# Kernel optimization log

Measured on AMD Instinct MI355X. Metric: run time of the kernel, lower is better.

Reference implementation:

```python
"""Hybrid streaming encoder trunk: one inference step for two request groups that share weights.

Per layer (DEPTH layers):
  h = RMSNorm(x) * (1 + scale1(c)) + shift1(c)
  z = h @ w_in + b_in, one combined projection whose columns are split between the mLSTM branch,
      the HGRN2 branch and the two per-channel merge gates
  mLSTM branch (8 heads x 256): causal depthwise conv (width 4) + SiLU on q/k columns, exponential
      input gate, sigmoid forget gate, running-max stabiliser, chunkwise-parallel matrix memory,
      per-head RMSNorm, sigmoid output gate, projection to D_MODEL
  HGRN2 branch (16 heads, key/forget dim 128, value dim 128): forget gate with layer-wise lower bound,
      key = 1 - forget, chunkwise gated linear recurrence, per-head RMSNorm, sigmoid output gate,
      projection to D_MODEL
  merged = sigmoid(gA) * branchA + sigmoid(gB) * branchB ; x += gate1(c) * (merged @ w_o)
  h = RMSNorm(x) * (1 + scale2(c)) + shift2(c) ; x += gate2(c) * (relu(h @ w_up)^2 @ w_down)
Final RMSNorm.

All recurrences are exact per-frame causal recurrences; chunks of CHUNK frames are only a blocking
device, so a frame reads itself and earlier frames (which is within the chunk-causal reach).

Inputs:
  x_prompt (BATCH, SEQ, D_MODEL)          first SEQ frames of BATCH new streams (positions 0..SEQ-1)
  x_sample (DEC_BATCH, DEC_SEQ, D_MODEL)  next frames of DEC_BATCH running streams (positions PAST_LEN..)
  cache_conv    (DEPTH, DEC_BATCH, CONV_W-1, 2*MA_WIDTH)   last pre-conv mLSTM q/k rows
  state_mlstm_C (DEPTH, DEC_BATCH, MA_HEADS, MA_HEAD_DIM, MA_HEAD_DIM)  stabilised matrix memory
  state_mlstm_n (DEPTH, DEC_BATCH, MA_HEADS, MA_HEAD_DIM)  stabilised normaliser
  state_mlstm_m (DEPTH, DEC_BATCH, MA_HEADS)               running-max stabiliser
  state_hgrn    (DEPTH, DEC_BATCH, HB_HEADS, HB_KEY_DIM, HB_VAL_DIM)  HGRN2 expanded state
  c_prompt (BATCH, D_MODEL), c_sample (DEC_BATCH, D_MODEL)  conditioning vectors
  weights with leading DEPTH axis (final_g is (D_MODEL,))
Returns the tuple
  (y_prompt (BATCH, SEQ, D_MODEL), y_sample (DEC_BATCH, DEC_SEQ, D_MODEL),
   conv_p (DEPTH, BATCH, CONV_W-1, 2*MA_WIDTH), C_p (DEPTH, BATCH, MA_HEADS, MA_HEAD_DIM, MA_HEAD_DIM),
   n_p (DEPTH, BATCH, MA_HEADS, MA_HEAD_DIM), m_p (DEPTH, BATCH, MA_HEADS),
   S_p (DEPTH, BATCH, HB_HEADS, HB_KEY_DIM, HB_VAL_DIM),
   conv_s, C_s, n_s, m_s, S_s  (same layouts with DEC_BATCH))
"""
import jax, jax.numpy as jnp
from jax import lax
import numpy as np

D_MODEL = 2048
BATCH = 4
SEQ = 4096
DEPTH = 4
DEC_BATCH = 8
DEC_SEQ = 16

CHUNK = 64
MA_HEADS = 8
MA_HEAD_DIM = 256
MA_WIDTH = MA_HEADS * MA_HEAD_DIM
CONV_W = 4
HB_HEADS = 16
HB_KEY_DIM = 128
HB_VAL_DIM = 128
HB_WIDTH = HB_HEADS * HB_KEY_DIM
HB_VWIDTH = HB_HEADS * HB_VAL_DIM
D_FF = 4 * D_MODEL
N_IN = 4 * MA_WIDTH + 2 * HB_WIDTH + 2 * HB_VWIDTH + 2 * D_MODEL + 2 * MA_HEADS
EPS = 1e-6
NEG = -1e30


def rmsnorm(x, g):
    xf = x.astype(jnp.float32)
    y = xf * lax.rsqrt(jnp.mean(xf * xf, axis=-1, keepdims=True) + EPS)
    return (y * g.astype(jnp.float32)).astype(x.dtype)


def head_rmsnorm(h, g):
    y = h * lax.rsqrt(jnp.mean(h * h, axis=-1, keepdims=True) + EPS)
    return y.reshape(h.shape[:2] + (-1,)) * g.astype(jnp.float32)


def to_chunks(a, L):
    B, T = a.shape[:2]
    return jnp.swapaxes(a.reshape((B, T // L, L) + a.shape[2:]), 0, 1)


def from_chunks(a):
    a = jnp.swapaxes(a, 0, 1)
    return a.reshape((a.shape[0], a.shape[1] * a.shape[2]) + a.shape[3:])


def causal_dwconv(buf, u, w, b):
    full = jnp.concatenate([buf.astype(jnp.float32), u], axis=1)
    T = u.shape[1]
    wf = w.astype(jnp.float32)
    y = b.astype(jnp.float32) + full[:, 0:T] * wf[0]
    for j in range(1, CONV_W):
        y = y + full[:, j:j + T] * wf[j]
    return y, full[:, -(CONV_W - 1):]


def mlstm_step(carry, inp):
    c_mat, n_vec, m_run = carry
    q, k, v, ig, lf = inp
    L = q.shape[1]
    mask = jnp.tril(jnp.ones((L, L), dtype=bool))
    b = jnp.swapaxes(jnp.cumsum(lf, axis=1), 1, 2)
    igt = jnp.swapaxes(ig, 1, 2)
    log_d = jnp.where(mask, b[..., :, None] - b[..., None, :] + igt[..., None, :], NEG)
    log_inter = b + m_run[..., None]
    m_t = jnp.maximum(log_inter, jnp.max(log_d, axis=-1))
    d = jnp.exp(log_d - m_t[..., None])
    w_inter = jnp.exp(log_inter - m_t)
    s = jnp.einsum('blhd,bshd->bhls', q, k) * d
    num = (jnp.einsum('bhls,bshv->blhv', s, v)
           + jnp.swapaxes(w_inter, 1, 2)[..., None] * jnp.einsum('blhd,bhdv->blhv', q, c_mat))
    qn = jnp.sum(s, axis=-1) + w_inter * jnp.einsum('blhd,bhd->bhl', q, n_vec)
    denom = jnp.maximum(jnp.abs(qn), jnp.exp(-m_t))
    h = num / jnp.swapaxes(denom, 1, 2)[..., None]
    w_last = jnp.swapaxes(d[..., -1, :], 1, 2)[..., None]
    decay = w_inter[..., -1]
    c_new = decay[..., None, None] * c_mat + jnp.einsum('bshd,bshv->bhdv', k * w_last, v)
    n_new = decay[..., None] * n_vec + jnp.sum(k * w_last, axis=1)
    return (c_new, n_new, m_t[..., -1]), h


def mlstm_scan(q, k, v, ig, lf, c0, n0, m0):
    L = min(CHUNK, q.shape[1])
    xs = (to_chunks(q, L), to_chunks(k, L), to_chunks(v, L), to_chunks(ig, L), to_chunks(lf, L))
    init = (c0.astype(jnp.float32), n0.astype(jnp.float32), m0.astype(jnp.float32))
    (c1, n1, m1), h = lax.scan(mlstm_step, init, xs)
    return from_chunks(h), c1, n1, m1


def hgrn_step(s_mat, inp):
    q, k, v, lf = inp
    L = q.shape[1]
    mask = jnp.tril(jnp.ones((L, L), dtype=bool))[:, :, None, None]
    b = jnp.cumsum(lf, axis=1)
    decay = jnp.exp(jnp.where(mask, b[:, :, None] - b[:, None, :], NEG))
    a = jnp.einsum('btshd,bshd->bhts', decay * q[:, :, None], k)
    o = jnp.einsum('bhts,bshv->bthv', a, v) + jnp.einsum('bthd,bhdv->bthv', q * jnp.exp(b), s_mat)
    b_last = b[:, -1]
    s_new = (jnp.exp(b_last)[..., None] * s_mat
             + jnp.einsum('bshd,bshv->bhdv', k * jnp.exp(b_last[:, None] - b), v))
    return s_new, o


def hgrn_scan(q, k, v, lf, s0):
    L = min(CHUNK, q.shape[1])
    xs = (to_chunks(q, L), to_chunks(k, L), to_chunks(v, L), to_chunks(lf, L))
    s1, o = lax.scan(hgrn_step, s0.astype(jnp.float32), xs)
    return from_chunks(o), s1


def mixer_block(h, conv_buf, c0, n0, m0, s0, lb, w_in, b_in, conv_w, conv_b,
                ma_norm, hb_norm, w_br_a, w_br_b, w_o):
    B, T, _ = h.shape
    dt = h.dtype
    z = (h @ w_in + b_in).astype(jnp.float32)
    cuts = [int(i) for i in np.cumsum([2 * MA_WIDTH, MA_WIDTH, MA_WIDTH, HB_WIDTH, HB_WIDTH,
                                      HB_VWIDTH, HB_VWIDTH, D_MODEL, D_MODEL, MA_HEADS])]
    qk_a, v_a, o_a, q_b, f_b, i_b, og_b, g_a, g_b, ig_a, fg_a = jnp.split(z, cuts, axis=-1)
    qk_a, new_buf = causal_dwconv(conv_buf, qk_a, conv_w, conv_b)
    q_a, k_a = jnp.split(jax.nn.silu(qk_a), 2, axis=-1)
    q_a = q_a.reshape(B, T, MA_HEADS, MA_HEAD_DIM)
    k_a = k_a.reshape(B, T, MA_HEADS, MA_HEAD_DIM) * (MA_HEAD_DIM ** -0.5)
    v_a = v_a.reshape(B, T, MA_HEADS, MA_HEAD_DIM)
    h_a, c1, n1, m1 = mlstm_scan(q_a, k_a, v_a, ig_a, jax.nn.log_sigmoid(fg_a), c0, n0, m0)
    y_a = head_rmsnorm(h_a, ma_norm) * jax.nn.sigmoid(o_a)
    lb = lb.astype(jnp.float32)
    f_gate = lb + (1.0 - lb) * jax.nn.sigmoid(f_b)
    log_f = jnp.log(f_gate)
    k_b = (1.0 - lb) * jax.nn.sigmoid(-f_b)
    q_b = jax.nn.silu(q_b)
    hshape = (B, T, HB_HEADS, HB_KEY_DIM)
    h_b, s1 = hgrn_scan(q_b.reshape(hshape), k_b.reshape(hshape),
                        i_b.reshape(B, T, HB_HEADS, HB_VAL_DIM), log_f.reshape(hshape), s0)
    y_b = head_rmsnorm(h_b, hb_norm) * jax.nn.sigmoid(og_b)
    merged = (jax.nn.sigmoid(g_a) * (y_a.astype(dt) @ w_br_a)
              + jax.nn.sigmoid(g_b) * (y_b.astype(dt) @ w_br_b))
    out = merged.astype(dt) @ w_o
    return out, new_buf, c1, n1, m1, s1


def trunk(x, c, conv_c, st_c, st_n, st_m, st_s, lb_all, ada_w, ada_b, norm1_g, norm2_g,
          w_in, b_in, conv_w, conv_b, ma_norm, hb_norm, w_br_a, w_br_b, w_o, w_up, w_down, final_g):
    cs = jax.nn.silu(c)
    bufs, cms, nvs, mrs, sms = [], [], [], [], []
    for l in range(DEPTH):
        mod = (cs @ ada_w[l] + ada_b[l])[:, None, :]
        sh1, sc1, g1, sh2, sc2, g2 = jnp.split(mod, 6, axis=-1)
        h = rmsnorm(x, norm1_g[l]) * (1 + sc1) + sh1
        out, buf, c1, n1, m1, s1 = mixer_block(h, conv_c[l], st_c[l], st_n[l], st_m[l], st_s[l], lb_all[l],
                                               w_in[l], b_in[l], conv_w[l], conv_b[l], ma_norm[l], hb_norm[l],
                                               w_br_a[l], w_br_b[l], w_o[l])
        x = x + (g1 * out).astype(x.dtype)
        h = rmsnorm(x, norm2_g[l]) * (1 + sc2) + sh2
        u = jnp.square(jax.nn.relu(h @ w_up[l]))
        x = x + (g2 * (u @ w_down[l])).astype(x.dtype)
        bufs.append(buf); cms.append(c1); nvs.append(n1); mrs.append(m1); sms.append(s1)
    y = rmsnorm(x, final_g)
    return y, jnp.stack(bufs), jnp.stack(cms), jnp.stack(nvs), jnp.stack(mrs), jnp.stack(sms)


def setup_inputs(seed: int = 0) -> dict:
    key = jax.random.key(seed)
    ks = jax.random.split(key, 32)
    f32 = jnp.float32

    def nrm(k, shape, s):
        return jax.random.normal(k, shape, f32) * s

    D = D_MODEL
    b_in = nrm(ks[13], (DEPTH, N_IN), 0.02)
    fg_off = jax.random.uniform(ks[14], (DEPTH, MA_HEADS), f32, minval=3.0, maxval=6.0)
    b_in = b_in.at[:, N_IN - MA_HEADS:].add(fg_off)
    return {
        'x_prompt': nrm(ks[0], (BATCH, SEQ, D), 1.0),
        'x_sample': nrm(ks[1], (DEC_BATCH, DEC_SEQ, D), 1.0),
        'cache_conv': nrm(ks[2], (DEPTH, DEC_BATCH, CONV_W - 1, 2 * MA_WIDTH), 1.0),
        'state_mlstm_C': nrm(ks[3], (DEPTH, DEC_BATCH, MA_HEADS, MA_HEAD_DIM, MA_HEAD_DIM), 0.1),
        'state_mlstm_n': nrm(ks[4], (DEPTH, DEC_BATCH, MA_HEADS, MA_HEAD_DIM), 0.1),
        'state_mlstm_m': nrm(ks[5], (DEPTH, DEC_BATCH, MA_HEADS), 1.0),
        'state_hgrn': nrm(ks[6], (DEPTH, DEC_BATCH, HB_HEADS, HB_KEY_DIM, HB_VAL_DIM), 0.3),
        'c_prompt': nrm(ks[7], (BATCH, D), 1.0),
        'c_sample': nrm(ks[8], (DEC_BATCH, D), 1.0),
        'ada_w': nrm(ks[9], (DEPTH, D, 6 * D), 0.5 * D ** -0.5),
        'ada_b': nrm(ks[10], (DEPTH, 6 * D), 0.02),
        'norm1_g': 1.0 + nrm(ks[11], (DEPTH, D), 0.02),
        'norm2_g': 1.0 + nrm(ks[12], (DEPTH, D), 0.02),
        'w_in': nrm(ks[15], (DEPTH, D, N_IN), D ** -0.5),
        'b_in': b_in,
        'conv_w': nrm(ks[16], (DEPTH, CONV_W, 2 * MA_WIDTH), 0.5),
        'conv_b': nrm(ks[17], (DEPTH, 2 * MA_WIDTH), 0.02),
        'ma_norm': 1.0 + nrm(ks[18], (DEPTH, MA_WIDTH), 0.02),
        'hgrn_lb_raw': nrm(ks[19], (DEPTH, HB_WIDTH), 1.0),
        'hb_norm': 1.0 + nrm(ks[20], (DEPTH, HB_VWIDTH), 0.02),
        'w_br_a': nrm(ks[21], (DEPTH, MA_WIDTH, D), MA_WIDTH ** -0.5),
        'w_br_b': nrm(ks[22], (DEPTH, HB_VWIDTH, D), HB_VWIDTH ** -0.5),
        'w_o': nrm(ks[23], (DEPTH, D, D), D ** -0.5),
        'w_up': nrm(ks[24], (DEPTH, D, D_FF), D ** -0.5),
        'w_down': nrm(ks[25], (DEPTH, D_FF, D), D_FF ** -0.5),
        'final_g': 1.0 + nrm(ks[26], (D,), 0.02),
    }


def reference(x_prompt, x_sample, cache_conv, state_mlstm_C, state_mlstm_n, state_mlstm_m, state_hgrn,
              c_prompt, c_sample, ada_w, ada_b, norm1_g, norm2_g, w_in, b_in, conv_w, conv_b, ma_norm,
              hgrn_lb_raw, hb_norm, w_br_a, w_br_b, w_o, w_up, w_down, final_g):
    lb_sm = jax.nn.softmax(hgrn_lb_raw.astype(jnp.float32), axis=0)
    lb_all = jnp.cumsum(lb_sm, axis=0) - lb_sm[0]
    weights = (ada_w, ada_b, norm1_g, norm2_g, w_in, b_in, conv_w, conv_b, ma_norm, hb_norm,
               w_br_a, w_br_b, w_o, w_up, w_down, final_g)
    bp = x_prompt.shape[0]
    f32 = jnp.float32
    z_conv = jnp.zeros((DEPTH, bp, CONV_W - 1, 2 * MA_WIDTH), f32)
    z_c = jnp.zeros((DEPTH, bp, MA_HEADS, MA_HEAD_DIM, MA_HEAD_DIM), f32)
    z_n = jnp.zeros((DEPTH, bp, MA_HEADS, MA_HEAD_DIM), f32)
    z_m = jnp.zeros((DEPTH, bp, MA_HEADS), f32)
    z_s = jnp.zeros((DEPTH, bp, HB_HEADS, HB_KEY_DIM, HB_VAL_DIM), f32)
    y_prompt, conv_p, c_p, n_p, m_p, s_p = trunk(x_prompt, c_prompt, z_conv, z_c, z_n, z_m, z_s,
                                                 lb_all, *weights)
    y_sample, conv_s, c_s, n_s, m_s, s_s = trunk(x_sample, c_sample, cache_conv, state_mlstm_C,
                                                 state_mlstm_n, state_mlstm_m, state_hgrn,
                                                 lb_all, *weights)
    return (y_prompt, y_sample, conv_p, c_p, n_p, m_p, s_p, conv_s, c_s, n_s, m_s, s_s)
```

## Files before the change

kernel.hip:

```cpp
#include <hip/hip_runtime.h>
#include <cstdio>
#include <cstdint>
#ifndef MK_PER_PHASE
#define MK_PER_PHASE 0
#endif
namespace pg8 {
#define PG8_LAS __attribute__((address_space(3)))
typedef unsigned short bf16_t;
typedef short bf16x8 __attribute__((ext_vector_type(8)));
typedef float f32x4 __attribute__((ext_vector_type(4)));
typedef unsigned u32x4 __attribute__((ext_vector_type(4)));
constexpr int BM = 256, BK = 64, HALF = 128, HTB = HALF * BK * 2  , STAGE_BYTES = 8 * HTB, NXCD = 8, WGM = 8;

__host__ __device__ __forceinline__ int lds_byte(int r, int c) { const int st = (r >> 4) * 2 + (c >> 5), rr = r & 15, cc = c & 31, ob = rr * 64 + cc * 2; return st * 1024 + (ob ^ (((ob >> 9) & 1) << 5)); }
__host__ __device__ __forceinline__ void stage_rc(int b, int& R, int& C) { const int st = b / 1024, sb = b % 1024, swz = sb ^ (((sb >> 9) & 1) << 5); R = (st >> 1) * 16 + swz / 64; C = (st & 1) * 32 + (swz % 64) / 2; }
__host__ __device__ __forceinline__ int perm32(int rho) { const int n = rho >> 4, i = rho & 15; return 8 * (i >> 2) + 4 * n + (i & 3); }

struct Unit { int pm, pn, k0, nt, half; };
struct Gemm { const bf16_t* A; const bf16_t* Bt; int M, N, K; };

struct StaticOrder {
    int nM, nN, nwg, G, c;
    __host__ __device__ void init(int M, int N, int G_, int c_) { nM = M / BM; nN = N / BM; nwg = nM * nN; G = G_; c = c_; }
    __host__ __device__ __forceinline__ bool next(int i, Unit& u) const {
        const long L = (long)i * G + c; if (L >= nwg) return false;
        int wgid = (int)L; { const int q = nwg / NXCD, r = nwg % NXCD, xcd = wgid % NXCD, off = wgid / NXCD; wgid = (xcd < r ? xcd * (q + 1) : r * (q + 1) + (xcd - r) * q) + off; }
        const int nig = WGM * nN, gid = wgid / nig, fm = gid * WGM, gsz = (nM - fm) < WGM ? (nM - fm) : WGM;
        u.pm = fm + ((wgid % nig) % gsz); u.pn = (wgid % nig) / gsz; return true;
    }
    __device__ __forceinline__ void a_ready(const Unit&) const {}
    __device__ __forceinline__ void done(const Unit&) const {}
};

struct SplitOrder {
    int nM, nN, nwg, G, c, S, ntK;
    __device__ __forceinline__ void init(int Mfull, int N, int K, int S_, int G_, int c_) { nM = Mfull / BM; nN = N / BM; nwg = nM * nN; G = G_; c = c_; S = S_; ntK = K / BK; }
    __device__ __forceinline__ bool next(int i, Unit& u) const {
        const long L = (long)i * G + c; const bool full = L < nwg; const int j = full ? 0 : (int)(L - nwg);
        if (!full && j >= nN * S) return false;
        int wgid = full ? (int)L : 0; { const int q = nwg / NXCD, r = nwg % NXCD, xcd = wgid % NXCD, off = wgid / NXCD; wgid = (xcd < r ? xcd * (q + 1) : r * (q + 1) + (xcd - r) * q) + off; }
        const int nig = WGM * nN, gid = wgid / nig, fm = gid * WGM, gsz = (nM - fm) < WGM ? (nM - fm) : WGM;
        const int pm_f = fm + ((wgid % nig) % gsz), pn_f = (wgid % nig) / gsz;
        const int nts = ntK / S;
        const int pm = full ? pm_f : nM, pn = full ? pn_f : (j % nN), k0 = full ? 0 : (j / nN) * nts, nt = full ? ntK : nts, half = full ? 0 : 1;
        u = Unit{pm, pn, k0, nt, half}; return true;
    }
    __device__ __forceinline__ void a_ready(const Unit&) const {}
    __device__ __forceinline__ void done(const Unit&) const {}
};

__device__ __forceinline__ unsigned cvt_pk_bf16(float lo, float hi) { unsigned r; asm volatile("v_cvt_pk_bf16_f32 %0, %1, %2" : "=v"(r) : "v"(lo), "v"(hi)); return r; }
typedef float f32x2 __attribute__((ext_vector_type(2)));
template <class Epi, class Sched, bool ALIGN_EPI = false, bool SP2 = false>
__device__ __forceinline__ void gemm_phase(PG8_LAS unsigned char* lds, const Gemm g, const Sched& S, const Epi& E) {
    int tid_ = threadIdx.x; asm volatile("" : "+v"(tid_));
    const int tid = tid_, wid = __builtin_amdgcn_readfirstlane(tid >> 6), lane = tid & 63, wr = wid >> 2, wc = wid & 3, fr = lane & 15, fq = lane >> 4;
    const int K = g.K;
    unsigned voffA[2], voffB[2];
#pragma unroll
    for (int i = 0; i < 2; ++i) { int R, C; stage_rc(tid * 16 + i * 8192, R, C); const int Rb = Epi::PERM ? ((R & ~31) + perm32(R & 31)) : R;
        voffA[i] = (unsigned)(R * K + C) * 2u; voffB[i] = (unsigned)(Rb * K + C) * 2u; }
    const size_t kstep = (size_t)(BK * 2);
    const size_t hstep = (size_t)HALF * K * 2;
    const size_t tstep = 2 * hstep;
    const unsigned ldsw = (unsigned)wid * 1024u;
    const int aoff = lds_byte(wr * 64 + fr, fq * 8), boff = lds_byte(wc * 32 + fr, fq * 8);
#define PG8_SA(b, h) (((b) * 2 + (h)) * HTB)
#define PG8_SB(b, h) ((4 + (b) * 2 + (h)) * HTB)
#define PG8_STAGE(bufoff, gbase, voff) do { _Pragma("unroll") for (int _i = 0; _i < 2; ++_i) \
        __builtin_amdgcn_global_load_lds((const unsigned*)((const char*)(gbase) + (voff)[_i]), (PG8_LAS unsigned*)(lds + (bufoff) + ldsw + _i * 8192), 16, 0, 0); } while (0)
#define PG8_LDA(dst, b, h) do { _Pragma("unroll") for (int m = 0; m < 4; ++m) _Pragma("unroll") for (int k = 0; k < 2; ++k) dst[m][k] = *(const PG8_LAS bf16x8*)(lds + PG8_SA(b, h) + aoff + m * 2048 + k * 1024); } while (0)
#define PG8_LDB(dst, b, h) do { _Pragma("unroll") for (int n = 0; n < 2; ++n) _Pragma("unroll") for (int k = 0; k < 2; ++k) dst[n][k] = *(const PG8_LAS bf16x8*)(lds + PG8_SB(b, h) + boff + n * 2048 + k * 1024); } while (0)
#define PG8_MMA(ai, bj, At, Bt) do { __builtin_amdgcn_s_setprio(1); _Pragma("unroll") for (int m = 0; m < 4; ++m) _Pragma("unroll") for (int n = 0; n < 2; ++n) _Pragma("unroll") for (int k = 0; k < 2; ++k) \
        acc[ai][bj][m][n] = __builtin_amdgcn_mfma_f32_16x16x32_bf16(Bt[n][k], At[m][k], acc[ai][bj][m][n], 0, 0, 0); __builtin_amdgcn_s_setprio(0); } while (0)
#define PG8_WAIT_V(n) asm volatile("s_waitcnt vmcnt(" #n ")" ::: "memory")
#define PG8_WAIT_L(n) asm volatile("s_waitcnt lgkmcnt(" #n ")" ::: "memory")
#define PG8_BAR __builtin_amdgcn_s_barrier()
#define PG8_SCHED __builtin_amdgcn_sched_barrier(0)
    Unit cur, nxt; int ui = 0;
    if (!S.next(0, cur)) return;
    f32x4 acc[2][2][4][2];
#pragma unroll
    for (int a = 0; a < 2; ++a)
#pragma unroll
        for (int b = 0; b < 2; ++b)
#pragma unroll
            for (int m = 0; m < 4; ++m)
#pragma unroll
                for (int n = 0; n < 2; ++n) acc[a][b][m][n] = (f32x4){0.f, 0.f, 0.f, 0.f};
    bf16x8 At[4][2], B0[2][2], B1[2][2];
    const char* cA = (const char*)g.A + (size_t)cur.pm * tstep + (size_t)cur.k0 * kstep; const char* cB = (const char*)g.Bt + (size_t)cur.pn * tstep + (size_t)cur.k0 * kstep;
    S.a_ready(cur);
    if constexpr (SP2) {
        PG8_STAGE(PG8_SB(0, 0), cB, voffB); PG8_STAGE(PG8_SB(0, 1), cB + hstep, voffB); PG8_STAGE(PG8_SA(0, 0), cA, voffA); PG8_STAGE(PG8_SA(0, 1), cA + hstep, voffA);
        if (wr == 1) PG8_BAR;
        PG8_WAIT_V(2); PG8_BAR;
        PG8_STAGE(PG8_SB(1, 0), cB + kstep, voffB); PG8_STAGE(PG8_SA(1, 0), cA + kstep, voffA); PG8_STAGE(PG8_SB(1, 1), cB + hstep + kstep, voffB);
        PG8_WAIT_V(6); PG8_BAR;
    } else {
        PG8_STAGE(PG8_SB(0, 0), cB, voffB); PG8_STAGE(PG8_SA(0, 0), cA, voffA); PG8_STAGE(PG8_SB(0, 1), cB + hstep, voffB); PG8_STAGE(PG8_SA(0, 1), cA + hstep, voffA);
        if (wr == 1) PG8_BAR;
        PG8_WAIT_V(4); PG8_BAR;
        PG8_STAGE(PG8_SB(1, 0), cB + kstep, voffB); PG8_STAGE(PG8_SA(1, 0), cA + kstep, voffA); PG8_STAGE(PG8_SB(1, 1), cB + hstep + kstep, voffB);
        PG8_WAIT_V(6); PG8_BAR;
    }
    for (;;) {
        const bool has_next = S.next(ui + 1, nxt);
        const char* nA = has_next ? (const char*)g.A + (size_t)nxt.pm * tstep + (size_t)nxt.k0 * kstep : cA; const char* nB = has_next ? (const char*)g.Bt + (size_t)nxt.pn * tstep + (size_t)nxt.k0 * kstep : cB;
        const int nt = cur.nt; const bool fullrows = (cur.half == 0);
        for (int t = 0; t < nt; t += 2) {
            const bool last = (t == nt - 2);
            const char* a1 = cA + (size_t)(t + 1) * kstep;
            const char* a2 = last ? nA : cA + (size_t)(t + 2) * kstep; const char* b2 = last ? nB : cB + (size_t)(t + 2) * kstep;
            const char* a3 = a2 + kstep; const char* b3 = b2 + kstep;
            if (last && has_next) S.a_ready(nxt);
            if constexpr (SP2) {
            PG8_LDB(B0, 0, 0); PG8_LDB(B1, 0, 1); PG8_SCHED; PG8_LDA(At, 0, 0); PG8_STAGE(PG8_SA(1, 1), a1 + hstep, voffA);
            PG8_WAIT_V(8); PG8_WAIT_L(0); PG8_BAR; PG8_MMA(0, 0, At, B0); PG8_MMA(0, 1, At, B1); PG8_BAR; PG8_SCHED;
            PG8_LDA(At, 0, 1); PG8_STAGE(PG8_SB(0, 0), b2, voffB); PG8_STAGE(PG8_SB(0, 1), b2 + hstep, voffB); PG8_STAGE(PG8_SA(0, 0), a2, voffA);
            PG8_WAIT_V(8); PG8_WAIT_L(0); PG8_BAR; if (fullrows) { PG8_MMA(1, 0, At, B0); PG8_MMA(1, 1, At, B1); } PG8_BAR; PG8_SCHED;
            PG8_LDB(B0, 1, 0); PG8_LDB(B1, 1, 1); PG8_SCHED; PG8_LDA(At, 1, 0); PG8_STAGE(PG8_SA(0, 1), a2 + hstep, voffA);
            PG8_WAIT_V(8); PG8_WAIT_L(0); PG8_BAR; PG8_MMA(0, 0, At, B0); PG8_MMA(0, 1, At, B1); PG8_BAR; PG8_SCHED;
            PG8_LDA(At, 1, 1); PG8_STAGE(PG8_SB(1, 0), b3, voffB); PG8_STAGE(PG8_SB(1, 1), b3 + hstep, voffB); PG8_STAGE(PG8_SA(1, 0), a3, voffA);
            PG8_WAIT_V(8); PG8_WAIT_L(0); PG8_BAR; if (fullrows) { PG8_MMA(1, 0, At, B0); PG8_MMA(1, 1, At, B1); } PG8_BAR; PG8_SCHED;
            } else {
            PG8_LDB(B0, 0, 0); PG8_SCHED; PG8_LDA(At, 0, 0); PG8_STAGE(PG8_SA(1, 1), a1 + hstep, voffA);
            PG8_WAIT_L(8); PG8_BAR; PG8_WAIT_L(0); PG8_MMA(0, 0, At, B0); PG8_BAR; PG8_SCHED;
            PG8_LDB(B1, 0, 1); PG8_STAGE(PG8_SB(0, 0), b2, voffB);
            PG8_BAR; PG8_WAIT_L(0); PG8_MMA(0, 1, At, B1); PG8_BAR;
            PG8_LDA(At, 0, 1); PG8_STAGE(PG8_SA(0, 0), a2, voffA);
            PG8_BAR; PG8_WAIT_L(0); if (fullrows) PG8_MMA(1, 0, At, B0); PG8_BAR; PG8_SCHED;
            PG8_STAGE(PG8_SB(0, 1), b2 + hstep, voffB);
            PG8_WAIT_V(6); PG8_BAR; if (fullrows) PG8_MMA(1, 1, At, B1); PG8_BAR;
            PG8_LDB(B0, 1, 0); PG8_SCHED; PG8_LDA(At, 1, 0); PG8_STAGE(PG8_SA(0, 1), a2 + hstep, voffA);
            PG8_WAIT_L(8); PG8_BAR; PG8_WAIT_L(0); PG8_MMA(0, 0, At, B0); PG8_BAR; PG8_SCHED;
            PG8_LDB(B1, 1, 1); PG8_STAGE(PG8_SB(1, 0), b3, voffB);
            PG8_BAR; PG8_WAIT_L(0); PG8_MMA(0, 1, At, B1); PG8_BAR;
            PG8_LDA(At, 1, 1); PG8_STAGE(PG8_SA(1, 0), a3, voffA);
            PG8_BAR; PG8_WAIT_L(0); if (fullrows) PG8_MMA(1, 0, At, B0); PG8_BAR; PG8_SCHED;
            PG8_STAGE(PG8_SB(1, 1), b3 + hstep, voffB);
            PG8_WAIT_V(6); PG8_BAR; if (fullrows) PG8_MMA(1, 1, At, B1); PG8_BAR;
            }
        }
        if constexpr (ALIGN_EPI) { if (wr == 0) PG8_BAR; }
        if constexpr (!Epi::AFTER_DRAIN) { E(acc, cur, wr, wc, fr, fq); S.done(cur); }
        if (!has_next) break;
#pragma unroll
        for (int a = 0; a < 2; ++a)
#pragma unroll
            for (int b = 0; b < 2; ++b)
#pragma unroll
                for (int m = 0; m < 4; ++m)
#pragma unroll
                    for (int n = 0; n < 2; ++n) acc[a][b][m][n] = (f32x4){0.f, 0.f, 0.f, 0.f};
        cur = nxt; cA = nA; cB = nB; ++ui;
        if constexpr (ALIGN_EPI) { if (wr == 1) PG8_BAR; }
    }
    PG8_WAIT_V(0);
    if constexpr (!ALIGN_EPI) { if (wr == 0) PG8_BAR; }
    PG8_BAR;
    if constexpr (Epi::AFTER_DRAIN) { E.fused(acc, cur, wr, wc, fr, fq, lds, wid, lane); S.done(cur); }
#undef PG8_SA
#undef PG8_SB
#undef PG8_STAGE
#undef PG8_LDA
#undef PG8_LDB
#undef PG8_MMA
#undef PG8_WAIT_V
#undef PG8_WAIT_L
#undef PG8_BAR
#undef PG8_SCHED
}
}

constexpr int D = 2048, NB = 4, SEQ = 4096, DEPTH = 4, NSB = 8, SSEQ = 16;
constexpr int MPR = NB * SEQ;
constexpr int MS = NSB * SSEQ;
constexpr int M = MPR + MS;
constexpr int MP = 16640;
constexpr int NIN = 20496, NINP = 20736;
constexpr int DFF = 8192;
constexpr int ZQK = 0, ZVA = 4096, ZOA = 6144, ZQB = 8192, ZFB = 10240, ZIB = 12288, ZOGB = 14336, ZGA = 16384, ZGB = 18432, ZGT = 20480;
constexpr int MODW = 6 * D;
constexpr float EPS = 1e-6f;
constexpr int NCHUNKS = NB * (SEQ / 64) + NSB;

__device__ __forceinline__ int row_batch(int r) { int b = r < MPR ? (r >> 12) : 4 + ((r - MPR) >> 4); return b > 11 ? 11 : b; }
__device__ __forceinline__ float bf2f(unsigned short b) { return __uint_as_float(((unsigned)b) << 16); }
__device__ __forceinline__ float sigm(float x) { return __builtin_amdgcn_rcpf(1.0f + __expf(-x)); }

namespace pg8 {
__device__ __forceinline__ void unpack8(const u32x4 w, float (&f)[8]) {
    f[0] = __uint_as_float(w.x << 16); f[1] = __uint_as_float(w.x & 0xffff0000u); f[2] = __uint_as_float(w.y << 16); f[3] = __uint_as_float(w.y & 0xffff0000u);
    f[4] = __uint_as_float(w.z << 16); f[5] = __uint_as_float(w.z & 0xffff0000u); f[6] = __uint_as_float(w.w << 16); f[7] = __uint_as_float(w.w & 0xffff0000u);
}
struct EpiZ {
    static constexpr bool PERM = true, AFTER_DRAIN = false;
    bf16_t* Z; const float* bias; float* G;
    __device__ __forceinline__ void operator()(const f32x4 (&acc)[2][2][4][2], const Unit& u, int wr, int wc, int fr, int fq) const {
        const int row0 = u.pm * BM + wr * 64 + fr, col0 = u.pn * BM + wc * 32 + 8 * fq;
        const bool gates = (u.pn == 80) && (wc == 0) && (fq < 2);
#pragma unroll
        for (int bj = 0; bj < 2; ++bj) {
            const f32x4 b0 = *(const f32x4*)(bias + col0 + bj * HALF), b1 = *(const f32x4*)(bias + col0 + bj * HALF + 4);
#pragma unroll
            for (int ai = 0; ai < 2; ++ai)
#pragma unroll
                for (int m = 0; m < 4; ++m) { const int row = row0 + ai * HALF + m * 16; bf16_t* rowp = Z + (size_t)row * NINP + col0;
                    const f32x4 v0 = acc[ai][bj][m][0] + b0, v1 = acc[ai][bj][m][1] + b1;
                    u32x4 w; w.x = cvt_pk_bf16(v0[0], v0[1]); w.y = cvt_pk_bf16(v0[2], v0[3]); w.z = cvt_pk_bf16(v1[0], v1[1]); w.w = cvt_pk_bf16(v1[2], v1[3]);
                    *(u32x4*)(rowp + bj * HALF) = w;
                    if (bj == 0 && gates) { float* gp = G + (size_t)row * 16 + 8 * fq; *(f32x4*)gp = v0; *(f32x4*)(gp + 4) = v1; } }
        }
    }
};
struct EpiGateTmp {
    static constexpr bool PERM = true, AFTER_DRAIN = false;
    const bf16_t* Zg; float* T;
    __device__ __forceinline__ void operator()(const f32x4 (&acc)[2][2][4][2], const Unit& u, int wr, int wc, int fr, int fq) const {
        const int row0 = u.pm * BM + wr * 64 + fr, col0 = u.pn * BM + wc * 32 + 8 * fq;
#pragma unroll
        for (int ai = 0; ai < 2; ++ai)
#pragma unroll
            for (int m = 0; m < 4; ++m) { const int row = row0 + ai * HALF + m * 16;
#pragma unroll
                for (int bj = 0; bj < 2; ++bj) { const int c = col0 + bj * HALF; float gz[8]; unpack8(*(const u32x4*)(Zg + (size_t)row * NINP + c), gz);
                    f32x4 v0 = acc[ai][bj][m][0], v1 = acc[ai][bj][m][1];
#pragma unroll
                    for (int j = 0; j < 4; ++j) { v0[j] *= sigm(gz[j]); v1[j] *= sigm(gz[4 + j]); }
                    float* tp = T + (size_t)row * D + c; *(f32x4*)tp = v0; *(f32x4*)(tp + 4) = v1; } }
    }
};
struct EpiMerge {
    static constexpr bool PERM = true, AFTER_DRAIN = false;
    const bf16_t* Zg; const float* T; bf16_t* O;
    __device__ __forceinline__ void operator()(const f32x4 (&acc)[2][2][4][2], const Unit& u, int wr, int wc, int fr, int fq) const {
        const int row0 = u.pm * BM + wr * 64 + fr, col0 = u.pn * BM + wc * 32 + 8 * fq;
#pragma unroll
        for (int ai = 0; ai < 2; ++ai)
#pragma unroll
            for (int m = 0; m < 4; ++m) { const int row = row0 + ai * HALF + m * 16;
#pragma unroll
                for (int bj = 0; bj < 2; ++bj) { const int c = col0 + bj * HALF; float gz[8]; unpack8(*(const u32x4*)(Zg + (size_t)row * NINP + c), gz);
                    const float* tp = T + (size_t)row * D + c; f32x4 v0 = *(const f32x4*)tp, v1 = *(const f32x4*)(tp + 4);
#pragma unroll
                    for (int j = 0; j < 4; ++j) { v0[j] += acc[ai][bj][m][0][j] * sigm(gz[j]); v1[j] += acc[ai][bj][m][1][j] * sigm(gz[4 + j]); }
                    u32x4 w; w.x = cvt_pk_bf16(v0[0], v0[1]); w.y = cvt_pk_bf16(v0[2], v0[3]); w.z = cvt_pk_bf16(v1[0], v1[1]); w.w = cvt_pk_bf16(v1[2], v1[3]);
                    *(u32x4*)(O + (size_t)row * D + c) = w; } }
    }
};
struct EpiResid {
    static constexpr bool PERM = false, AFTER_DRAIN = false;
    float* X; const float* gate;
    __device__ __forceinline__ void operator()(const f32x4 (&acc)[2][2][4][2], const Unit& u, int wr, int wc, int fr, int fq) const {
        const int row0 = u.pm * BM + wr * 64 + fr, col0 = u.pn * BM + wc * 32 + 4 * fq;
#pragma unroll
        for (int ai = 0; ai < 2; ++ai)
#pragma unroll
            for (int m = 0; m < 4; ++m) { const int row = row0 + ai * HALF + m * 16; const float* gp = gate + (size_t)row_batch(row) * MODW + col0; float* xp = X + (size_t)row * D + col0;
#pragma unroll
                for (int bj = 0; bj < 2; ++bj)
#pragma unroll
                    for (int n = 0; n < 2; ++n) { const int o = bj * HALF + n * 16; const f32x4 gv = *(const f32x4*)(gp + o);
                        if (!u.half) { const f32x4 xv = *(const f32x4*)(xp + o); *(f32x4*)(xp + o) = xv + gv * acc[ai][bj][m][n]; }
                        else if (ai == 0) { const f32x4 d = gv * acc[ai][bj][m][n];
#pragma unroll
                            for (int e = 0; e < 4; ++e) __hip_atomic_fetch_add(xp + o + e, d[e], __ATOMIC_RELAXED, __HIP_MEMORY_SCOPE_AGENT); } }
                asm volatile("" ::: "memory"); }
    }
};
struct EpiRelu2 {
    static constexpr bool PERM = true, AFTER_DRAIN = false;
    bf16_t* O; int ldc;
    __device__ __forceinline__ void operator()(const f32x4 (&acc)[2][2][4][2], const Unit& u, int wr, int wc, int fr, int fq) const {
        const int row0 = u.pm * BM + wr * 64 + fr, col0 = u.pn * BM + wc * 32 + 8 * fq;
#pragma unroll
        for (int ai = 0; ai < 2; ++ai)
#pragma unroll
            for (int m = 0; m < 4; ++m) { bf16_t* rowp = O + (size_t)(row0 + ai * HALF + m * 16) * ldc + col0;
#pragma unroll
                for (int bj = 0; bj < 2; ++bj) { f32x4 v0 = acc[ai][bj][m][0], v1 = acc[ai][bj][m][1];
#pragma unroll
                    for (int j = 0; j < 4; ++j) { const float a = fmaxf(v0[j], 0.f), b = fmaxf(v1[j], 0.f); v0[j] = a * a; v1[j] = b * b; }
                    u32x4 w; w.x = cvt_pk_bf16(v0[0], v0[1]); w.y = cvt_pk_bf16(v0[2], v0[3]); w.z = cvt_pk_bf16(v1[0], v1[1]); w.w = cvt_pk_bf16(v1[2], v1[3]);
                    *(u32x4*)(rowp + bj * HALF) = w; } }
    }
};
}

constexpr size_t MiB = 1u << 20;
constexpr size_t WS_CTL = 0, CTL_ZERO_BYTES = 1 * MiB;
constexpr size_t WS_MOD = 1 * MiB;
constexpr size_t WS_LB = 4 * MiB;
constexpr size_t WS_BIN = 4 * MiB + 65536;
constexpr size_t WS_E1 = 5 * MiB, WS_E2 = 8 * MiB;
constexpr size_t WS_G = 11 * MiB;
constexpr size_t WS_W = 16 * MiB;
constexpr size_t W_WIN = 0, W_WBA = 81 * MiB, W_WBB = 89 * MiB, W_WO = 97 * MiB, W_WUP = 105 * MiB, W_WDN = 137 * MiB, W_LAYER = 169 * MiB;
constexpr size_t WS_X = 692 * MiB;
constexpr size_t WS_H = 822 * MiB;
constexpr size_t WS_Z = 887 * MiB;
constexpr size_t WS_QA = 1546 * MiB;
constexpr size_t WS_KA = 1611 * MiB;
constexpr size_t WS_QB = 1676 * MiB;
constexpr size_t WS_KB = 1741 * MiB;
constexpr size_t WS_HA = 1806 * MiB;
constexpr size_t WS_HB = 1936 * MiB;
constexpr size_t WS_GP = 2066 * MiB;
constexpr size_t WS_END = 2072 * MiB;
static_assert((size_t)NINP * D * 2 <= 81 * MiB && (size_t)MP * NINP * 2 <= (WS_QA - WS_Z) && (size_t)MP * D * 2 == 65 * MiB && WS_W + 4 * W_LAYER <= WS_X, "ws map");
constexpr int CW_BAR = 4096;

constexpr size_t O_YP = 0, O_YS = O_YP + (size_t)MPR * D, O_CONVP = O_YS + (size_t)MS * D, O_CP = O_CONVP + (size_t)DEPTH * NB * 3 * 4096,
    O_NP = O_CP + (size_t)DEPTH * NB * 8 * 65536, O_MP = O_NP + (size_t)DEPTH * NB * 8 * 256, O_SP = O_MP + (size_t)DEPTH * NB * 8,
    O_CONVS = O_SP + (size_t)DEPTH * NB * 16 * 16384, O_CS = O_CONVS + (size_t)DEPTH * NSB * 3 * 4096, O_NS = O_CS + (size_t)DEPTH * NSB * 8 * 65536,
    O_MS = O_NS + (size_t)DEPTH * NSB * 8 * 256, O_SS = O_MS + (size_t)DEPTH * NSB * 8, O_END = O_SS + (size_t)DEPTH * NSB * 16 * 16384;

constexpr int RING_OFF = 0, RING_BYTES = 131072;
constexpr int LDS_BYTES = 155648;
constexpr int MISC_OFF = LDS_BYTES - 256;
constexpr int SC_Q = 0, SC_K = 33792, SC_VT = 67584, SC_VW = 79104, SC_CT = 90624, SC_P = 132864, SC_H = 142080, SC_END = 151296;
constexpr int LQB = 528;
constexpr int LVB = 144;
constexpr int HS_Q = 0, HS_K = 17408, HS_VT = 34816, HS_ST = 44032, HS_P = 61440, HS_H = 70656;
constexpr int LHB = 272;
static_assert(SC_END <= MISC_OFF, "LDS map");

#define GAS __attribute__((address_space(1)))
#define LAS __attribute__((address_space(3)))
#define DI __device__ __forceinline__
typedef unsigned short bf16;
typedef float f32x4 __attribute__((ext_vector_type(4)));
typedef unsigned u32x2 __attribute__((ext_vector_type(2)));
typedef unsigned u32x4 __attribute__((ext_vector_type(4)));
typedef short bf16x8 __attribute__((ext_vector_type(8)));
typedef GAS unsigned gu32;
#define RLX_AGENT __ATOMIC_RELAXED, __HIP_MEMORY_SCOPE_AGENT
#define LDS_WAIT() asm volatile("s_waitcnt lgkmcnt(0)" ::: "memory")
#define VM_WAIT() asm volatile("s_waitcnt vmcnt(0)" ::: "memory")
DI unsigned f2bf(float f) { unsigned u = __float_as_uint(f); return (u + 0x7fffu + ((u >> 16) & 1u)) >> 16; }
DI unsigned pk2(float lo, float hi) { return f2bf(lo) | (f2bf(hi) << 16); }
DI float wave_sum(float v) {
#pragma unroll
    for (int o = 1; o < 64; o <<= 1) v += __shfl_xor(v, o);
    return v;
}
DI unsigned cvtpk(float lo, float hi) { unsigned r; asm volatile("v_cvt_pk_bf16_f32 %0, %1, %2" : "=v"(r) : "v"(lo), "v"(hi)); return r; }
DI float logsig(float x) { return fminf(x, 0.f) - __logf(1.0f + __expf(-fabsf(x))); }
#define XB_TMO      128
#define XB_XCNT(j)  (256  + 64 * (j))
#define XB_XSUB(j)  (1280 + 64 * (j))
#define XB_XGEN(j)  (2304 + 64 * (j))
#define XB_TOP      3328
#define XB_TOPGEN   3392
#define XCD_BAR_WORDS 3456
#define XB_SPIN_CAP (1u << 18)

__device__ __forceinline__ unsigned xb_ld(unsigned* p)              { return __hip_atomic_load(p, __ATOMIC_RELAXED, __HIP_MEMORY_SCOPE_AGENT); }
__device__ __forceinline__ unsigned xb_add(unsigned* p, unsigned v) { return __hip_atomic_fetch_add(p, v, __ATOMIC_RELAXED, __HIP_MEMORY_SCOPE_AGENT); }
__device__ __forceinline__ unsigned xb_xcc_id() { return (unsigned)__builtin_amdgcn_s_getreg((3 << 11) | 20) & 0xFu; }
#define XB_SPIN(cond, bar) do { unsigned _sp = 0; while (cond) { __builtin_amdgcn_s_sleep(1); \
    if ((++_sp & 255u) == 0u) { if (xb_ld(&(bar)[XB_TMO])) break; if (_sp > XB_SPIN_CAP) { atomicAdd(&(bar)[XB_TMO], 1u); break; } } } } while (0)

__device__ __forceinline__ bool xb_tid0() { int t = threadIdx.x; asm volatile("" : "+v"(t)); return t == 0; }
struct XcdBarrier {
    unsigned* bar; unsigned x;
    volatile LAS unsigned* st;
};

__device__ __forceinline__ XcdBarrier xcd_barrier_post(unsigned* bar, volatile LAS unsigned* st) {
    XcdBarrier b; b.bar = bar; b.x = xb_xcc_id(); b.st = st;
    if (xb_tid0()) (void)xb_add(&bar[XB_XCNT(b.x)], 1u);
    return b;
}
__device__ __forceinline__ void xcd_barrier_complete(unsigned* bar, unsigned x, unsigned& nloc, unsigned& nx) {
    const unsigned G = gridDim.x * gridDim.y * gridDim.z;
    unsigned sum, cnt, mine, sp = 0u;
    for (;;) {
        sum = 0u; cnt = 0u; mine = 0u;
#pragma unroll
        for (unsigned j = 0; j < 16; ++j) { const unsigned c = xb_ld(&bar[XB_XCNT(j)]); sum += c; cnt += (c > 0u) ? 1u : 0u; mine = (j == x) ? c : mine; }
        if (sum == G) break;
        __builtin_amdgcn_s_sleep(1);
        if ((++sp & 255u) == 0u) { if (xb_ld(&bar[XB_TMO])) break; if (sp > XB_SPIN_CAP) { atomicAdd(&bar[XB_TMO], 1u); break; } }
    }
    nloc = mine > 0u ? mine : 1u; nx = cnt > 0u ? cnt : 1u;
}

__device__ __forceinline__ void xcd_barrier(const XcdBarrier& b) {
    asm volatile("s_waitcnt vmcnt(0)" ::: "memory");
    __syncthreads();
    if (xb_tid0()) {
        unsigned* bar = b.bar;
        __builtin_amdgcn_s_waitcnt(0);
        unsigned nloc = b.st[0], nx = b.st[1];
        if (nloc == 0u) { xcd_barrier_complete(bar, b.x, nloc, nx); b.st[0] = nloc; b.st[1] = nx; }
        const unsigned old = xb_add(&bar[XB_XSUB(b.x)], 1u);
        const unsigned gen = old / nloc;
        if (old + 1u == (gen + 1u) * nloc) {
            __builtin_amdgcn_fence(__ATOMIC_RELEASE, "agent");
            asm volatile("s_waitcnt vmcnt(0)" ::: "memory");
            const unsigned og = xb_add(&bar[XB_TOP], 1u);
            const unsigned tg = og / nx;
            if (og + 1u == (tg + 1u) * nx) xb_add(&bar[XB_TOPGEN], 1u);
            else XB_SPIN(xb_ld(&bar[XB_TOPGEN]) == tg, bar);
            __builtin_amdgcn_fence(__ATOMIC_ACQUIRE, "agent");
            xb_add(&bar[XB_XGEN(b.x)], 1u);
            asm volatile("s_waitcnt vmcnt(0)" ::: "memory");
        } else {
            XB_SPIN(xb_ld(&bar[XB_XGEN(b.x)]) == gen, bar);
            __builtin_amdgcn_fence(__ATOMIC_ACQUIRE, "agent");
            asm volatile("s_waitcnt vmcnt(0)" ::: "memory");
        }
    }
    __syncthreads();
}

struct Ctx { LAS unsigned char* lds; unsigned char* ws; const float* const* in; float* out; int tid, lane, wave, G, bid; };

DI void p0_transpose_item(const float* W, int K, int Nsrc, int Npad, bf16* WT, LAS float* scr, int item, int lane) {
    const int nblk = Npad / 64, kb = item / nblk, nb = item % nblk, k0 = 64 * kb, n0 = 64 * nb;
    const int nq = lane & 15, kr = lane >> 4; const int n = n0 + 4 * nq; const bool ok = n < Nsrc;
    f32x4 v[16];
#pragma unroll
    for (int i = 0; i < 16; ++i) v[i] = ok ? *(const GAS f32x4*)(W + (size_t)(k0 + 4 * i + kr) * Nsrc + n) : (f32x4){0.f, 0.f, 0.f, 0.f};
#pragma unroll
    for (int i = 0; i < 16; ++i) { LAS float* s = scr + (4 * i + kr) * 65 + 4 * nq; s[0] = v[i].x; s[1] = v[i].y; s[2] = v[i].z; s[3] = v[i].w; }
    LDS_WAIT(); asm volatile("" ::: "memory");
#pragma unroll
    for (int j = 0; j < 8; ++j) { const int pr = lane + 64 * j, nn = pr >> 3, c = pr & 7; const LAS float* s = scr + (8 * c) * 65 + nn;
        u32x4 o; o.x = pk2(s[0 * 65], s[1 * 65]); o.y = pk2(s[2 * 65], s[3 * 65]); o.z = pk2(s[4 * 65], s[5 * 65]); o.w = pk2(s[6 * 65], s[7 * 65]);
        *(GAS u32x4*)(WT + (size_t)(n0 + nn) * K + k0 + 8 * c) = o; }
    LDS_WAIT(); asm volatile("" ::: "memory");
}

DI void p0_prologue(const Ctx& F) {
    const float* const* in = F.in;
    const int gw = F.bid * 8 + F.wave, NGW = F.G * 8;
    const int gt = F.bid * 512 + F.tid, NGT = F.G * 512;
    {
        LAS float* scr = (LAS float*)(F.lds + F.wave * 16640);
        constexpr int I0 = 32 * (NINP / 64), I1 = 32 * 32, I4 = 32 * 128, I5 = 128 * 32, IL = I0 + 3 * I1 + I4 + I5;
        for (int it = gw; it < DEPTH * IL; it += NGW) {
            const int l = it / IL; int r = it % IL;
            unsigned char* wl = F.ws + WS_W + (size_t)l * W_LAYER;
            if (r < I0) { p0_transpose_item(in[13] + (size_t)l * D * NIN, D, NIN, NINP, (bf16*)(wl + W_WIN), scr, r, F.lane); continue; } r -= I0;
            if (r < I1) { p0_transpose_item(in[20] + (size_t)l * D * D, D, D, D, (bf16*)(wl + W_WBA), scr, r, F.lane); continue; } r -= I1;
            if (r < I1) { p0_transpose_item(in[21] + (size_t)l * D * D, D, D, D, (bf16*)(wl + W_WBB), scr, r, F.lane); continue; } r -= I1;
            if (r < I1) { p0_transpose_item(in[22] + (size_t)l * D * D, D, D, D, (bf16*)(wl + W_WO), scr, r, F.lane); continue; } r -= I1;
            if (r < I4) { p0_transpose_item(in[23] + (size_t)l * D * DFF, D, DFF, DFF, (bf16*)(wl + W_WUP), scr, r, F.lane); continue; } r -= I4;
            p0_transpose_item(in[24] + (size_t)l * DFF * D, DFF, D, D, (bf16*)(wl + W_WDN), scr, r, F.lane);
        }
    }
    __syncthreads();
    {
        LAS float* csT = (LAS float*)F.lds;
        LAS float* red = (LAS float*)(F.lds + 98304);
        for (int i = F.tid; i < 12 * D; i += 512) { const int r = i / D, k = i % D; const float c = r < 4 ? in[7][r * D + k] : in[8][(r - 4) * D + k]; csT[k * 12 + r] = c * sigm(c); }
        __syncthreads();
        float* MOD = (float*)(F.ws + WS_MOD);
        for (int u = F.bid; u < DEPTH * (MODW / 64); u += F.G) {
            const int l = u / (MODW / 64), j = (u % (MODW / 64)) * 64 + F.lane;
            const float* wp = in[9] + (size_t)l * D * MODW + (size_t)(256 * F.wave) * MODW + j;
            float acc[12];
#pragma unroll
            for (int r = 0; r < 12; ++r) acc[r] = 0.f;
#pragma unroll 32
            for (int k = 0; k < 256; ++k) { const float w = wp[(size_t)k * MODW]; const LAS f32x4* cp = (const LAS f32x4*)(csT + (256 * F.wave + k) * 12);
                const f32x4 c0 = cp[0], c1 = cp[1], c2 = cp[2];
                acc[0] += c0[0] * w; acc[1] += c0[1] * w; acc[2] += c0[2] * w; acc[3] += c0[3] * w; acc[4] += c1[0] * w; acc[5] += c1[1] * w; acc[6] += c1[2] * w; acc[7] += c1[3] * w;
                acc[8] += c2[0] * w; acc[9] += c2[1] * w; acc[10] += c2[2] * w; acc[11] += c2[3] * w; }
#pragma unroll
            for (int r = 0; r < 12; ++r) red[(F.wave * 12 + r) * 64 + F.lane] = acc[r];
            __syncthreads();
            for (int i = F.tid; i < 12 * 64; i += 512) { const int r = i / 64, c = i % 64; float s = 0.f;
#pragma unroll
                for (int w = 0; w < 8; ++w) s += red[(w * 12 + r) * 64 + c];
                const int jj = (u % (MODW / 64)) * 64 + c; MOD[((size_t)l * 12 + r) * MODW + jj] = s + in[10][(size_t)l * MODW + jj]; }
            __syncthreads();
        }
    }
    {
        f32x4* X4 = (f32x4*)(F.ws + WS_X); const f32x4* xp = (const f32x4*)in[0]; const f32x4* xs = (const f32x4*)in[1];
        const size_t n_p = (size_t)MPR * D / 4, n_s = (size_t)MS * D / 4, n_all = (size_t)MP * D / 4;
        for (size_t i = gt; i < n_all; i += NGT) X4[i] = i < n_p ? xp[i] : (i < n_p + n_s ? xs[i - n_p] : (f32x4){0.f, 0.f, 0.f, 0.f});
        const size_t pad0 = (size_t)M * D * 2 / 16, pad1 = (size_t)MP * D * 2 / 16;
        u32x4* h4 = (u32x4*)(F.ws + WS_H); u32x4* a4 = (u32x4*)(F.ws + WS_QA); u32x4* b4 = (u32x4*)(F.ws + WS_KA);
        for (size_t i = pad0 + gt; i < pad1; i += NGT) { const u32x4 z = {0u, 0u, 0u, 0u}; h4[i] = z; a4[i] = z; b4[i] = z; }
    }
    {
        float* LB = (float*)(F.ws + WS_LB);
        for (int d = gt; d < 2048; d += NGT) { float r[4], mx = -1e30f;
#pragma unroll
            for (int l = 0; l < 4; ++l) { r[l] = in[18][l * 2048 + d]; mx = fmaxf(mx, r[l]); }
            float e[4], s = 0.f;
#pragma unroll
            for (int l = 0; l < 4; ++l) { e[l] = __expf(r[l] - mx); s += e[l]; }
            const float inv = 1.0f / s; float cum = 0.f;
#pragma unroll
            for (int l = 0; l < 4; ++l) { if (l > 0) cum += e[l] * inv; LB[l * 2048 + d] = cum; } }
        float* BIN = (float*)(F.ws + WS_BIN);
        for (int i = gt; i < DEPTH * NINP; i += NGT) { const int l = i / NINP, c = i % NINP; BIN[i] = c < NIN ? in[14][(size_t)l * NIN + c] : 0.f; }
    }
}

DI void norm_phase(const Ctx& F, const float* gain, const float* modl  , int sh_off, int sc_off) {
    const int gw = F.bid * 8 + F.wave, NGW = F.G * 8;
    const float* X = (const float*)(F.ws + WS_X); bf16* H = (bf16*)(F.ws + WS_H);
    for (int row = gw; row < M; row += NGW) {
        const GAS f32x4* xr = (const GAS f32x4*)(X + (size_t)row * D) + F.lane;
        f32x4 v[8]; float ss = 0.f;
#pragma unroll
        for (int j = 0; j < 8; ++j) { v[j] = xr[64 * j]; ss += (v[j].x * v[j].x + v[j].y * v[j].y) + (v[j].z * v[j].z + v[j].w * v[j].w); }
        const float rs = rsqrtf(wave_sum(ss) * (1.0f / D) + EPS);
        const float* mb = modl + (size_t)row_batch(row) * MODW;
        GAS u32x2* o8 = (GAS u32x2*)(H + (size_t)row * D) + F.lane;
#pragma unroll
        for (int j = 0; j < 8; ++j) { const int c = 4 * F.lane + 256 * j; const f32x4 g = *(const f32x4*)(gain + c), sc = *(const f32x4*)(mb + sc_off + c), sh = *(const f32x4*)(mb + sh_off + c);
            const f32x4 y = (v[j] * rs) * g * (sc + 1.0f) + sh; u32x2 w; w.x = pk2(y.x, y.y); w.y = pk2(y.z, y.w); o8[64 * j] = w; }
    }
}
DI void final_norm_phase(const Ctx& F) {
    const int gw = F.bid * 8 + F.wave, NGW = F.G * 8;
    const float* X = (const float*)(F.ws + WS_X); const float* gain = F.in[25];
    for (int row = gw; row < M; row += NGW) {
        const GAS f32x4* xr = (const GAS f32x4*)(X + (size_t)row * D) + F.lane;
        f32x4 v[8]; float ss = 0.f;
#pragma unroll
        for (int j = 0; j < 8; ++j) { v[j] = xr[64 * j]; ss += (v[j].x * v[j].x + v[j].y * v[j].y) + (v[j].z * v[j].z + v[j].w * v[j].w); }
        const float rs = rsqrtf(wave_sum(ss) * (1.0f / D) + EPS);
        GAS f32x4* o = (GAS f32x4*)(F.out + (size_t)row * D) + F.lane;
#pragma unroll
        for (int j = 0; j < 8; ++j) { const f32x4 g = *(const f32x4*)(gain + 4 * F.lane + 256 * j); o[64 * j] = (v[j] * rs) * g; }
    }
}

DI void prep_phase(const Ctx& F, int l) {
    const bf16* Z = (const bf16*)(F.ws + WS_Z);
    bf16* QA = (bf16*)(F.ws + WS_QA); bf16* KA = (bf16*)(F.ws + WS_KA); bf16* QB = (bf16*)(F.ws + WS_QB); bf16* KB = (bf16*)(F.ws + WS_KB);
    float* E1 = (float*)(F.ws + WS_E1); float* E2 = (float*)(F.ws + WS_E2);
    const float* LB = (const float*)(F.ws + WS_LB) + l * 2048;
    constexpr int NGC = 12, NCONV = M / 16, NHG = NCHUNKS * 8;
    const float* G = (const float*)(F.ws + WS_G); float* GP = (float*)(F.ws + WS_GP);
    const bool chainblk = F.bid < NGC && F.G > 2 * NGC;
    const int it_step = F.G > 2 * NGC ? (chainblk ? NGC + NCONV + NHG : F.G - NGC) : F.G;
    for (int it0 = F.bid; it0 < NGC + NCONV + NHG; it0 += it_step) {
        if (it0 < NGC) {
            const int chain = it0 * 8 + F.wave, lane = F.lane;
            const bool sample = chain >= 32; const int cc = sample ? chain - 32 : chain, b = cc >> 3, h = cc & 7;
            const int row0 = sample ? MPR + b * SSEQ : b * SEQ, nchunk = sample ? 1 : SEQ / 64, Tv = sample ? SSEQ : 64;
            float m_prev = sample ? F.in[5][((size_t)l * NSB + b) * 8 + h] : 0.f;
            for (int c = 0; c < nchunk; ++c) {
                const int r0 = row0 + 64 * c;
                const float igv = lane < Tv ? G[(size_t)(r0 + lane) * 16 + h] : -1e30f; const float lfv = lane < Tv ? logsig(G[(size_t)(r0 + lane) * 16 + 8 + h]) : 0.f;
                float bc = lfv;
#pragma unroll
                for (int o = 1; o < 64; o <<= 1) { const float y = __shfl_up(bc, o); if (lane >= o) bc += y; }
                float gm = igv - bc;
#pragma unroll
                for (int o = 1; o < 64; o <<= 1) { const float y = __shfl_up(gm, o); if (lane >= o) gm = fmaxf(gm, y); }
                const float mt = bc + fmaxf(gm, m_prev);
                const float winter = __expf(bc + m_prev - mt), enm = __expf(-mt);
                const float m_last = __shfl(mt, 63), b_last = __shfl(bc, 63);
                const float wlast = __expf(b_last - bc + igv - m_last);
                if (lane < Tv) { float* gp = GP + ((size_t)(r0 + lane) * 8 + h) * 8; *(f32x4*)gp = (f32x4){bc - mt, igv - bc, winter, enm}; *(f32x4*)(gp + 4) = (f32x4){wlast, mt, 0.f, 0.f}; }
                m_prev = m_last;
            }
            continue;
        }
        const int it = it0 - NGC;
        if (it < NCONV) {
            const int r0 = it * 16, c0 = 8 * F.tid; const bool sample = r0 >= MPR;
            const int t0 = sample ? 0 : (r0 & (SEQ - 1)); const int bs = sample ? (r0 - MPR) >> 4 : (r0 >> 12);
            float w[4][8], cb[8];
#pragma unroll
            for (int j = 0; j < 4; ++j) { const f32x4 a = *(const f32x4*)(F.in[15] + ((size_t)l * 4 + j) * 4096 + c0), b = *(const f32x4*)(F.in[15] + ((size_t)l * 4 + j) * 4096 + c0 + 4);
                w[j][0] = a.x; w[j][1] = a.y; w[j][2] = a.z; w[j][3] = a.w; w[j][4] = b.x; w[j][5] = b.y; w[j][6] = b.z; w[j][7] = b.w; }
            { const f32x4 a = *(const f32x4*)(F.in[16] + (size_t)l * 4096 + c0), b = *(const f32x4*)(F.in[16] + (size_t)l * 4096 + c0 + 4);
                cb[0] = a.x; cb[1] = a.y; cb[2] = a.z; cb[3] = a.w; cb[4] = b.x; cb[5] = b.y; cb[6] = b.z; cb[7] = b.w; }
            float z0[8], z1[8], z2[8];
            if (t0 == 0) {
                if (sample) { const float* cc = F.in[2] + (((size_t)l * NSB + bs) * 3) * 4096 + c0;
#pragma unroll
                    for (int e = 0; e < 8; ++e) { z0[e] = cc[e]; z1[e] = cc[4096 + e]; z2[e] = cc[8192 + e]; } }
                else {
#pragma unroll
                    for (int e = 0; e < 8; ++e) { z0[e] = 0.f; z1[e] = 0.f; z2[e] = 0.f; } }
            } else {
                pg8::unpack8(*(const u32x4*)(Z + (size_t)(r0 - 3) * NINP + c0), z0); pg8::unpack8(*(const u32x4*)(Z + (size_t)(r0 - 2) * NINP + c0), z1); pg8::unpack8(*(const u32x4*)(Z + (size_t)(r0 - 1) * NINP + c0), z2);
            }
            const bool last = sample || (t0 + 16 == SEQ);
            float* cout = F.out + (sample ? O_CONVS + (((size_t)l * NSB + bs) * 3) * 4096 : O_CONVP + (((size_t)l * NB + bs) * 3) * 4096) + c0;
#pragma unroll
            for (int rr = 0; rr < 16; ++rr) {
                float z3[8]; pg8::unpack8(*(const u32x4*)(Z + (size_t)(r0 + rr) * NINP + c0), z3);
                float y[8];
#pragma unroll
                for (int e = 0; e < 8; ++e) { const float a = cb[e] + w[0][e] * z0[e] + w[1][e] * z1[e] + w[2][e] * z2[e] + w[3][e] * z3[e]; y[e] = a * sigm(a); }
                if (c0 < 2048) { u32x4 o; o.x = pk2(y[0], y[1]); o.y = pk2(y[2], y[3]); o.z = pk2(y[4], y[5]); o.w = pk2(y[6], y[7]); *(u32x4*)(QA + (size_t)(r0 + rr) * D + c0) = o; }
                else { u32x4 o; o.x = pk2(y[0] * 0.0625f, y[1] * 0.0625f); o.y = pk2(y[2] * 0.0625f, y[3] * 0.0625f); o.z = pk2(y[4] * 0.0625f, y[5] * 0.0625f); o.w = pk2(y[6] * 0.0625f, y[7] * 0.0625f);
                    *(u32x4*)(KA + (size_t)(r0 + rr) * D + (c0 - 2048)) = o; }
                if (last && rr >= 13) { float* cp = cout + (size_t)(rr - 13) * 4096; *(f32x4*)cp = (f32x4){z3[0], z3[1], z3[2], z3[3]}; *(f32x4*)(cp + 4) = (f32x4){z3[4], z3[5], z3[6], z3[7]}; }
#pragma unroll
                for (int e = 0; e < 8; ++e) { z0[e] = z1[e]; z1[e] = z2[e]; z2[e] = z3[e]; }
            }
        } else {
            const int hi = it - NCONV, ci = hi >> 3, cbase = (hi & 7) * 256, d = F.tid & 255, hf = F.tid >> 8;
            const bool sample = ci >= NB * 64; const int r0 = sample ? MPR + (ci - NB * 64) * 16 : ci * 64; const int Tv = sample ? 16 : 64;
            LAS unsigned char* FBs = F.lds; LAS unsigned char* QBs = F.lds + 32768; LAS float* xch = (LAS float*)(F.lds + 65536);
#pragma unroll
            for (int i = 0; i < 4; ++i) { const int idx = F.tid + 512 * i, rr = idx >> 5, sg = idx & 31;
                if (rr < Tv) { *(LAS u32x4*)(FBs + rr * 512 + sg * 16) = *(const GAS u32x4*)(Z + (size_t)(r0 + rr) * NINP + ZFB + cbase + 8 * sg);
                               *(LAS u32x4*)(QBs + rr * 512 + sg * 16) = *(const GAS u32x4*)(Z + (size_t)(r0 + rr) * NINP + ZQB + cbase + 8 * sg); } }
            __syncthreads();
            const float lb = LB[cbase + d], oml = 1.0f - lb;
            float bc[32]; float run = 0.f;
#pragma unroll
            for (int i = 0; i < 32; ++i) { const int t = 32 * hf + i;
                if (t < Tv) { const float fb = fminf(fmaxf(bf2f(*(const LAS unsigned short*)(FBs + t * 512 + d * 2)), -30.f), 30.f); const float f = lb + oml * __builtin_amdgcn_rcpf(1.0f + __expf(-fb)); run += fmaxf(__logf(f), -60.0f); }
                bc[i] = run; }
            if (hf == 0) xch[d] = run;
            __syncthreads();
            const float base = hf ? xch[d] : 0.f; const float bR = hf ? base : run;
            if (hf) { E1[(size_t)ci * 2048 + cbase + d] = __expf(bR); E2[(size_t)ci * 2048 + cbase + d] = __expf(run); }
#pragma unroll
            for (int i = 0; i < 32; ++i) { const int t = 32 * hf + i;
                if (t < Tv) { const float fb = fminf(fmaxf(bf2f(*(const LAS unsigned short*)(FBs + t * 512 + d * 2)), -30.f), 30.f), qv = bf2f(*(const LAS unsigned short*)(QBs + t * 512 + d * 2));
                    const float e = __expf(-fb), s = __builtin_amdgcn_rcpf(1.0f + e), bt = base + bc[i];
                    const float q = qv * sigm(qv) * __expf(bt - bR), k = oml * e * s * __expf(bR - bt);
                    *(LAS unsigned short*)(QBs + t * 512 + d * 2) = (unsigned short)f2bf(q); *(LAS unsigned short*)(FBs + t * 512 + d * 2) = (unsigned short)f2bf(k); } }
            __syncthreads();
#pragma unroll
            for (int i = 0; i < 4; ++i) { const int idx = F.tid + 512 * i, rr = idx >> 5, sg = idx & 31;
                if (rr < Tv) { *(GAS u32x4*)(QB + (size_t)(r0 + rr) * D + cbase + 8 * sg) = *(const LAS u32x4*)(QBs + rr * 512 + sg * 16);
                               *(GAS u32x4*)(KB + (size_t)(r0 + rr) * D + cbase + 8 * sg) = *(const LAS u32x4*)(FBs + rr * 512 + sg * 16); } }
            __syncthreads();
        }
    }
}

DI void headnorm_phase(const Ctx& F, int l) {
    const int gw = F.bid * 8 + F.wave, NGW = F.G * 8;
    const bf16* Z = (const bf16*)(F.ws + WS_Z); const bf16* HA = (const bf16*)(F.ws + WS_HA); const bf16* HB = (const bf16*)(F.ws + WS_HB);
    bf16* YA = (bf16*)(F.ws + WS_QA); bf16* YB = (bf16*)(F.ws + WS_KA);
    const float* ga = F.in[17] + (size_t)l * 2048; const float* gb = F.in[19] + (size_t)l * 2048;
    for (int row = gw; row < M; row += NGW) {
        u32x4 ha[4], hb[4], oa[4], ob[4];
#pragma unroll
        for (int j = 0; j < 4; ++j) { const int c = 512 * j + 8 * F.lane;
            ha[j] = *(const GAS u32x4*)(HA + (size_t)row * D + c); hb[j] = *(const GAS u32x4*)(HB + (size_t)row * D + c);
            oa[j] = *(const GAS u32x4*)(Z + (size_t)row * NINP + ZOA + c); ob[j] = *(const GAS u32x4*)(Z + (size_t)row * NINP + ZOGB + c); }
#pragma unroll
        for (int j = 0; j < 4; ++j) { const int c = 512 * j + 8 * F.lane;
            { float hv[8], ov[8]; pg8::unpack8(ha[j], hv); pg8::unpack8(oa[j], ov); float ss = 0.f;
#pragma unroll
              for (int e = 0; e < 8; ++e) ss += hv[e] * hv[e];
#pragma unroll
              for (int o = 1; o < 32; o <<= 1) ss += __shfl_xor(ss, o);
              const float rs = rsqrtf(ss * (1.0f / 256.0f) + EPS); const f32x4 g0 = *(const f32x4*)(ga + c), g1 = *(const f32x4*)(ga + c + 4); float y[8];
#pragma unroll
              for (int e = 0; e < 8; ++e) y[e] = hv[e] * rs * (e < 4 ? g0[e] : g1[e - 4]) * sigm(ov[e]);
              u32x4 w; w.x = pk2(y[0], y[1]); w.y = pk2(y[2], y[3]); w.z = pk2(y[4], y[5]); w.w = pk2(y[6], y[7]); *(GAS u32x4*)(YA + (size_t)row * D + c) = w; }
            { float hv[8], ov[8]; pg8::unpack8(hb[j], hv); pg8::unpack8(ob[j], ov); float ss = 0.f;
#pragma unroll
              for (int e = 0; e < 8; ++e) ss += hv[e] * hv[e];
#pragma unroll
              for (int o = 1; o < 16; o <<= 1) ss += __shfl_xor(ss, o);
              const float rs = rsqrtf(ss * (1.0f / 128.0f) + EPS); const f32x4 g0 = *(const f32x4*)(gb + c), g1 = *(const f32x4*)(gb + c + 4); float y[8];
#pragma unroll
              for (int e = 0; e < 8; ++e) y[e] = hv[e] * rs * (e < 4 ? g0[e] : g1[e - 4]) * sigm(ov[e]);
              u32x4 w; w.x = pk2(y[0], y[1]); w.y = pk2(y[2], y[3]); w.z = pk2(y[4], y[5]); w.w = pk2(y[6], y[7]); *(GAS u32x4*)(YB + (size_t)row * D + c) = w; }
        }
    }
}

DI bf16x8 frag(const LAS unsigned char* base, int row, int ldb, int kbyte) { return *(const LAS bf16x8*)(base + row * ldb + kbyte); }
DI bf16x8 frag_t(const LAS unsigned char* base, int k0, int ldb, int col) {
    const LAS unsigned short* p = (const LAS unsigned short*)(base + k0 * ldb + col * 2); bf16x8 r;
#pragma unroll
    for (int j = 0; j < 8; ++j) r[j] = (short)p[j * (ldb / 2)];
    return r;
}
#define LBAR() do { asm volatile("s_waitcnt lgkmcnt(0)" ::: "memory"); __builtin_amdgcn_s_barrier(); asm volatile("" ::: "memory"); } while (0)
#define MFMA16(a, b, c) __builtin_amdgcn_mfma_f32_16x16x32_bf16((a), (b), (c), 0, 0, 0)

DI void mlstm_unit(LAS unsigned char* lds, const bf16* QA, const bf16* KA, const bf16* Z, const float* GP, bf16* HA,
                   int row0, int nchunk, int Tv, int h, int vs, const float* C0, const float* n0, const float* m0p, float* Cout, float* nout, float* mout) {
    int tid_ = threadIdx.x; asm volatile("" : "+v"(tid_));
    const int tid = tid_, lane = tid & 63, W = __builtin_amdgcn_readfirstlane(tid >> 6), g = lane >> 4, li = lane & 15;
    LAS unsigned char* Qs = lds + SC_Q; LAS unsigned char* Ks = lds + SC_K; LAS unsigned char* VT = lds + SC_VT; LAS unsigned char* VW = lds + SC_VW;
    LAS unsigned char* CTs = lds + SC_CT; LAS unsigned char* Ps = lds + SC_P; LAS unsigned char* Hs = lds + SC_H;
    f32x4 cacc[2][5];
#pragma unroll
    for (int di = 0; di < 2; ++di)
#pragma unroll
        for (int vi = 0; vi < 5; ++vi)
#pragma unroll
            for (int r = 0; r < 4; ++r) { const int d = 16 * (2 * W + di) + 4 * g + r; float v = 0.f;
                if (C0) { if (vi < 4) v = C0[(size_t)d * 256 + 64 * vs + 16 * vi + li]; else if (li == 0) v = n0[d]; }
                cacc[di][vi][r] = v; }
    float m_prev = m0p ? *m0p : 0.f;
    for (int i = tid; i < 16 * 72; i += 512) { const int rr = 64 + i / 72, cc = i % 72;
        *(LAS unsigned short*)(VT + rr * LVB + cc * 2) = (rr == 64 && cc < 64) ? (unsigned short)0x3F80 : (unsigned short)0; *(LAS unsigned short*)(VW + rr * LVB + cc * 2) = 0; }
    u32x4 pq[4], pk[4], pv; f32x4 pg0, pg1;
#define ML_PREFETCH(c) do { const int r0_ = row0 + 64 * (c); \
        _Pragma("unroll") for (int i = 0; i < 4; ++i) { const int idx = tid + 512 * i, rr = idx >> 5, sg = idx & 31; \
            if (rr < Tv) { pq[i] = *(const GAS u32x4*)(QA + (size_t)(r0_ + rr) * D + 256 * h + 8 * sg); pk[i] = *(const GAS u32x4*)(KA + (size_t)(r0_ + rr) * D + 256 * h + 8 * sg); } \
            else { pq[i] = (u32x4){0u, 0u, 0u, 0u}; pk[i] = (u32x4){0u, 0u, 0u, 0u}; } } \
        { const int rr = tid >> 3, sg = tid & 7; pv = rr < Tv ? *(const GAS u32x4*)(Z + (size_t)(r0_ + rr) * NINP + ZVA + 256 * h + 64 * vs + 8 * sg) : (u32x4){0u, 0u, 0u, 0u}; } \
        if (lane < Tv) { const float* gp_ = GP + ((size_t)(r0_ + lane) * 8 + h) * 8; pg0 = *(const GAS f32x4*)gp_; pg1 = *(const GAS f32x4*)(gp_ + 4); } \
        else { pg0 = (f32x4){0.f, -1e30f, 0.f, 1.f}; pg1 = (f32x4){0.f, 0.f, 0.f, 0.f}; } } while (0)
    ML_PREFETCH(0);
    for (int c = 0; c < nchunk; ++c) {
        const int r0 = row0 + 64 * c;
        const float gx = pg0[0], gy = pg0[1], winter = pg0[2], enm = pg0[3], wlast = pg1[0];
        const float m_last = __shfl(pg1[1], Tv - 1), decay = __shfl(winter, Tv - 1);
#pragma unroll
        for (int i = 0; i < 4; ++i) { const int idx = tid + 512 * i, rr = idx >> 5, sg = idx & 31; *(LAS u32x4*)(Qs + rr * LQB + sg * 16) = pq[i]; *(LAS u32x4*)(Ks + rr * LQB + sg * 16) = pk[i]; }
        { const int rr = tid >> 3, sg = tid & 7; const float wl = __shfl(wlast, rr); float vv[8]; pg8::unpack8(pv, vv);
#pragma unroll
          for (int j = 0; j < 8; j += 2) { const unsigned raw = (j == 0 ? pv.x : j == 2 ? pv.y : j == 4 ? pv.z : pv.w), sc = cvtpk(vv[j] * wl, vv[j + 1] * wl);
            *(LAS unsigned short*)(VT + (8 * sg + j) * LVB + rr * 2) = (unsigned short)(raw & 0xffffu); *(LAS unsigned short*)(VT + (8 * sg + j + 1) * LVB + rr * 2) = (unsigned short)(raw >> 16);
            *(LAS unsigned short*)(VW + (8 * sg + j) * LVB + rr * 2) = (unsigned short)(sc & 0xffffu); *(LAS unsigned short*)(VW + (8 * sg + j + 1) * LVB + rr * 2) = (unsigned short)(sc >> 16); } }
        if (W == 0) *(LAS unsigned short*)(VW + 64 * LVB + lane * 2) = (unsigned short)(cvtpk(wlast, wlast) & 0xffffu);
#pragma unroll
        for (int di = 0; di < 2; ++di)
#pragma unroll
            for (int vi = 0; vi < 5; ++vi) { u32x2 w; w.x = cvtpk(cacc[di][vi][0], cacc[di][vi][1]); w.y = cvtpk(cacc[di][vi][2], cacc[di][vi][3]);
                *(LAS u32x2*)(CTs + (16 * vi + li) * LQB + (16 * (2 * W + di) + 4 * g) * 2) = w; }
        LBAR();
        if (c + 1 < nchunk) ML_PREFETCH(c + 1);
        {
            const int tt = W & 3, sh = W >> 2;
            f32x4 sacc[2] = {{0.f, 0.f, 0.f, 0.f}, {0.f, 0.f, 0.f, 0.f}};
#pragma unroll
            for (int kk = 0; kk < 8; ++kk) { const bf16x8 bq = frag(Qs, 16 * tt + li, LQB, 64 * kk + 16 * g);
#pragma unroll
                for (int i = 0; i < 2; ++i) { const bf16x8 ak = frag(Ks, 16 * (2 * sh + i) + li, LQB, 64 * kk + 16 * g); sacc[i] = MFMA16(ak, bq, sacc[i]); } }
            const int t = 16 * tt + li; const float xt = __shfl(gx, t);
#pragma unroll
            for (int i = 0; i < 2; ++i) { float p[4];
#pragma unroll
                for (int r = 0; r < 4; ++r) { const int s = 16 * (2 * sh + i) + 4 * g + r; const float ys = __shfl(gy, s);
                    p[r] = (s <= t) ? sacc[i][r] * __expf(xt + ys) : 0.f; }
                u32x2 w; w.x = cvtpk(p[0], p[1]); w.y = cvtpk(p[2], p[3]); *(LAS u32x2*)(Ps + t * LVB + (16 * (2 * sh + i) + 4 * g) * 2) = w; }
        }
        LBAR();
        {
            const int tt = W & 3, vh = W >> 2; const int vt0 = 2 * vh, vt1 = 2 * vh + 1;
            f32x4 a1[3], a2[3];
#pragma unroll
            for (int i = 0; i < 3; ++i) { a1[i] = (f32x4){0.f, 0.f, 0.f, 0.f}; a2[i] = (f32x4){0.f, 0.f, 0.f, 0.f}; }
#pragma unroll
            for (int kk = 0; kk < 2; ++kk) { const bf16x8 ap = frag(Ps, 16 * tt + li, LVB, 64 * kk + 16 * g);
                a1[0] = MFMA16(ap, frag(VT, 16 * vt0 + li, LVB, 64 * kk + 16 * g), a1[0]); a1[1] = MFMA16(ap, frag(VT, 16 * vt1 + li, LVB, 64 * kk + 16 * g), a1[1]);
                a1[2] = MFMA16(ap, frag(VT, 64 + li, LVB, 64 * kk + 16 * g), a1[2]); }
#pragma unroll
            for (int kk = 0; kk < 8; ++kk) { const bf16x8 aq = frag(Qs, 16 * tt + li, LQB, 64 * kk + 16 * g);
                a2[0] = MFMA16(aq, frag(CTs, 16 * vt0 + li, LQB, 64 * kk + 16 * g), a2[0]); a2[1] = MFMA16(aq, frag(CTs, 16 * vt1 + li, LQB, 64 * kk + 16 * g), a2[1]);
                a2[2] = MFMA16(aq, frag(CTs, 64 + li, LQB, 64 * kk + 16 * g), a2[2]); }
#pragma unroll
            for (int r = 0; r < 4; ++r) { const int t = 16 * tt + 4 * g + r; const float wi = __shfl(winter, t), en = __shfl(enm, t);
                const float o2 = a1[2][r] + wi * a2[2][r]; const float qn = __shfl(o2, lane & 48); const float inv = __builtin_amdgcn_rcpf(fmaxf(fabsf(qn), en));
                const unsigned hw = cvtpk((a1[0][r] + wi * a2[0][r]) * inv, (a1[1][r] + wi * a2[1][r]) * inv);
                *(LAS unsigned short*)(Hs + t * LVB + (16 * vt0 + li) * 2) = (unsigned short)(hw & 0xffffu); *(LAS unsigned short*)(Hs + t * LVB + (16 * vt1 + li) * 2) = (unsigned short)(hw >> 16); }
        }
#pragma unroll
        for (int di = 0; di < 2; ++di)
#pragma unroll
            for (int vi = 0; vi < 5; ++vi) cacc[di][vi] = cacc[di][vi] * decay;
#pragma unroll
        for (int kk = 0; kk < 2; ++kk) { bf16x8 ak[2];
#pragma unroll
            for (int di = 0; di < 2; ++di) ak[di] = frag_t(Ks, 32 * kk + 8 * g, LQB, 16 * (2 * W + di) + li);
#pragma unroll
            for (int vi = 0; vi < 5; ++vi) { const bf16x8 bv = frag(VW, 16 * vi + li, LVB, 64 * kk + 16 * g);
#pragma unroll
                for (int di = 0; di < 2; ++di) cacc[di][vi] = MFMA16(ak[di], bv, cacc[di][vi]); } }
        m_prev = m_last;
        LBAR();
        { const int rr = tid >> 3, sg = tid & 7; if (rr < Tv) *(GAS u32x4*)(HA + (size_t)(r0 + rr) * D + 256 * h + 64 * vs + 8 * sg) = *(const LAS u32x4*)(Hs + rr * LVB + sg * 16); }
    }
#undef ML_PREFETCH
#pragma unroll
    for (int di = 0; di < 2; ++di)
#pragma unroll
        for (int r = 0; r < 4; ++r) { const int d = 16 * (2 * W + di) + 4 * g + r;
#pragma unroll
            for (int vi = 0; vi < 4; ++vi) Cout[(size_t)d * 256 + 64 * vs + 16 * vi + li] = cacc[di][vi][r];
            if (vs == 0 && li == 0) nout[d] = cacc[di][4][r]; }
    if (vs == 0 && tid == 0) *mout = m_prev;
}

DI void hgrn_unit(LAS unsigned char* lds, const bf16* QB, const bf16* KB, const bf16* Z, const float* E1, const float* E2, bf16* HB,
                  int row0, int nchunk, int Tv, int h, int vs, int ci0, const float* S0, float* Sout) {
    int tid_ = threadIdx.x; asm volatile("" : "+v"(tid_));
    const int tid = tid_, lane = tid & 63, W = __builtin_amdgcn_readfirstlane(tid >> 6), g = lane >> 4, li = lane & 15;
    LAS unsigned char* Qs = lds + HS_Q; LAS unsigned char* Ks = lds + HS_K; LAS unsigned char* VT = lds + HS_VT; LAS unsigned char* STs = lds + HS_ST; LAS unsigned char* Ps = lds + HS_P; LAS unsigned char* Hs = lds + HS_H;
    f32x4 sacc[4];
#pragma unroll
    for (int vi = 0; vi < 4; ++vi)
#pragma unroll
        for (int r = 0; r < 4; ++r) sacc[vi][r] = S0 ? S0[(size_t)(16 * W + 4 * g + r) * 128 + 64 * vs + 16 * vi + li] : 0.f;
    u32x4 pq[2], pk[2], pv; f32x4 pe1, pe2;
#define HG_PREFETCH(c) do { const int r0_ = row0 + 64 * (c); \
        _Pragma("unroll") for (int i = 0; i < 2; ++i) { const int idx = tid + 512 * i, rr = idx >> 4, sg = idx & 15; \
            if (rr < Tv) { pq[i] = *(const GAS u32x4*)(QB + (size_t)(r0_ + rr) * D + 128 * h + 8 * sg); pk[i] = *(const GAS u32x4*)(KB + (size_t)(r0_ + rr) * D + 128 * h + 8 * sg); } \
            else { pq[i] = (u32x4){0u, 0u, 0u, 0u}; pk[i] = (u32x4){0u, 0u, 0u, 0u}; } } \
        { const int rr = tid >> 3, sg = tid & 7; pv = rr < Tv ? *(const GAS u32x4*)(Z + (size_t)(r0_ + rr) * NINP + ZIB + 128 * h + 64 * vs + 8 * sg) : (u32x4){0u, 0u, 0u, 0u}; } \
        pe1 = *(const GAS f32x4*)(E1 + (size_t)(ci0 + (c)) * 2048 + 128 * h + 16 * W + 4 * g); pe2 = *(const GAS f32x4*)(E2 + (size_t)(ci0 + (c)) * 2048 + 128 * h + 16 * W + 4 * g); } while (0)
    HG_PREFETCH(0);
    for (int c = 0; c < nchunk; ++c) {
        const int r0 = row0 + 64 * c;
        const f32x4 e2 = pe2;
        f32x4 smid[4];
#pragma unroll
        for (int vi = 0; vi < 4; ++vi) smid[vi] = sacc[vi] * pe1;
#pragma unroll
        for (int i = 0; i < 2; ++i) { const int idx = tid + 512 * i, rr = idx >> 4, sg = idx & 15; *(LAS u32x4*)(Qs + rr * LHB + sg * 16) = pq[i]; *(LAS u32x4*)(Ks + rr * LHB + sg * 16) = pk[i]; }
        { const int rr = tid >> 3, sg = tid & 7; const unsigned wv[4] = {pv.x, pv.y, pv.z, pv.w};
#pragma unroll
          for (int j = 0; j < 8; ++j) *(LAS unsigned short*)(VT + (8 * sg + j) * LVB + rr * 2) = (unsigned short)((j & 1) ? (wv[j >> 1] >> 16) : (wv[j >> 1] & 0xffffu)); }
#pragma unroll
        for (int vi = 0; vi < 4; ++vi) { u32x2 w; w.x = cvtpk(smid[vi][0], smid[vi][1]); w.y = cvtpk(smid[vi][2], smid[vi][3]); *(LAS u32x2*)(STs + (16 * vi + li) * LHB + (16 * W + 4 * g) * 2) = w; }
        LBAR();
        if (c + 1 < nchunk) HG_PREFETCH(c + 1);
        {
            const int tt = W & 3, sh = W >> 2;
            f32x4 a[2] = {{0.f, 0.f, 0.f, 0.f}, {0.f, 0.f, 0.f, 0.f}};
#pragma unroll
            for (int kk = 0; kk < 4; ++kk) { const bf16x8 bq = frag(Qs, 16 * tt + li, LHB, 64 * kk + 16 * g);
#pragma unroll
                for (int i = 0; i < 2; ++i) a[i] = MFMA16(frag(Ks, 16 * (2 * sh + i) + li, LHB, 64 * kk + 16 * g), bq, a[i]); }
            const int t = 16 * tt + li;
#pragma unroll
            for (int i = 0; i < 2; ++i) { float p[4];
#pragma unroll
                for (int r = 0; r < 4; ++r) { const int s = 16 * (2 * sh + i) + 4 * g + r; p[r] = (s <= t) ? a[i][r] : 0.f; }
                u32x2 w; w.x = cvtpk(p[0], p[1]); w.y = cvtpk(p[2], p[3]); *(LAS u32x2*)(Ps + t * LVB + (16 * (2 * sh + i) + 4 * g) * 2) = w; }
        }
        LBAR();
        {
            const int tt = W & 3, vh = W >> 2;
            f32x4 o[2] = {{0.f, 0.f, 0.f, 0.f}, {0.f, 0.f, 0.f, 0.f}};
#pragma unroll
            for (int kk = 0; kk < 2; ++kk) { const bf16x8 ap = frag(Ps, 16 * tt + li, LVB, 64 * kk + 16 * g);
#pragma unroll
                for (int i = 0; i < 2; ++i) o[i] = MFMA16(ap, frag(VT, 16 * (2 * vh + i) + li, LVB, 64 * kk + 16 * g), o[i]); }
#pragma unroll
            for (int kk = 0; kk < 4; ++kk) { const bf16x8 aq = frag(Qs, 16 * tt + li, LHB, 64 * kk + 16 * g);
#pragma unroll
                for (int i = 0; i < 2; ++i) o[i] = MFMA16(aq, frag(STs, 16 * (2 * vh + i) + li, LHB, 64 * kk + 16 * g), o[i]); }
#pragma unroll
            for (int r = 0; r < 4; ++r) { const int t = 16 * tt + 4 * g + r;
                const unsigned hw = cvtpk(o[0][r], o[1][r]); *(LAS unsigned short*)(Hs + t * LVB + (16 * (2 * vh) + li) * 2) = (unsigned short)(hw & 0xffffu); *(LAS unsigned short*)(Hs + t * LVB + (16 * (2 * vh + 1) + li) * 2) = (unsigned short)(hw >> 16); }
        }
#pragma unroll
        for (int vi = 0; vi < 4; ++vi) sacc[vi] = smid[vi];
#pragma unroll
        for (int kk = 0; kk < 2; ++kk) { const bf16x8 ak = frag_t(Ks, 32 * kk + 8 * g, LHB, 16 * W + li);
#pragma unroll
            for (int vi = 0; vi < 4; ++vi) sacc[vi] = MFMA16(ak, frag(VT, 16 * vi + li, LVB, 64 * kk + 16 * g), sacc[vi]); }
#pragma unroll
        for (int vi = 0; vi < 4; ++vi) sacc[vi] = sacc[vi] * e2;
        LBAR();
        { const int rr = tid >> 3, sg = tid & 7; if (rr < Tv) *(GAS u32x4*)(HB + (size_t)(r0 + rr) * D + 128 * h + 64 * vs + 8 * sg) = *(const LAS u32x4*)(Hs + rr * LVB + sg * 16); }
    }
#undef HG_PREFETCH
#pragma unroll
    for (int vi = 0; vi < 4; ++vi)
#pragma unroll
        for (int r = 0; r < 4; ++r) Sout[(size_t)(16 * W + 4 * g + r) * 128 + 64 * vs + 16 * vi + li] = sacc[vi][r];
}

DI void scan_phase(const Ctx& F, int l) {
    const bf16* Z = (const bf16*)(F.ws + WS_Z);
    const bf16* QA = (const bf16*)(F.ws + WS_QA); const bf16* KA = (const bf16*)(F.ws + WS_KA); const bf16* QB = (const bf16*)(F.ws + WS_QB); const bf16* KB = (const bf16*)(F.ws + WS_KB);
    const float* GP = (const float*)(F.ws + WS_GP); const float* E1 = (const float*)(F.ws + WS_E1); const float* E2 = (const float*)(F.ws + WS_E2);
    bf16* HA = (bf16*)(F.ws + WS_HA); bf16* HB = (bf16*)(F.ws + WS_HB);
    for (int u = F.bid; u < 768; u += F.G) {
        int type, idx, sample;
        if (u < 128) { type = 0; idx = u; sample = 0; } else if (u < 256) { type = 1; idx = u - 128; sample = 0; }
        else if (u < 384) { type = 1; idx = u - 256; sample = 1; } else if (u < 512) { type = 0; idx = u - 384; sample = 1; }
        else if (u < 640) { type = 1; idx = u - 512 + 128; sample = 1; } else { type = 0; idx = u - 640 + 128; sample = 1; }
        if (type == 0) {
            const int b = idx >> 5, h = (idx >> 2) & 7, vs = idx & 3;
            const size_t so = sample ? (size_t)l * NSB + b : (size_t)l * NB + b;
            const float* C0 = sample ? F.in[3] + (so * 8 + h) * 65536 : nullptr; const float* n0 = sample ? F.in[4] + (so * 8 + h) * 256 : nullptr; const float* m0 = sample ? F.in[5] + so * 8 + h : nullptr;
            float* Co = F.out + (sample ? O_CS : O_CP) + (so * 8 + h) * 65536; float* no = F.out + (sample ? O_NS : O_NP) + (so * 8 + h) * 256; float* mo = F.out + (sample ? O_MS : O_MP) + so * 8 + h;
            mlstm_unit(F.lds, QA, KA, Z, GP, HA, sample ? MPR + b * SSEQ : b * SEQ, sample ? 1 : SEQ / 64, sample ? SSEQ : 64, h, vs, C0, n0, m0, Co, no, mo);
        } else {
            const int b = idx >> 5, h = (idx >> 1) & 15, vs = idx & 1;
            const size_t so = sample ? (size_t)l * NSB + b : (size_t)l * NB + b;
            const float* S0 = sample ? F.in[6] + (so * 16 + h) * 16384 : nullptr; float* So = F.out + (sample ? O_SS : O_SP) + (so * 16 + h) * 16384;
            hgrn_unit(F.lds, QB, KB, Z, E1, E2, HB, sample ? MPR + b * SSEQ : b * SEQ, sample ? 1 : SEQ / 64, sample ? SSEQ : 64, h, vs, sample ? NB * 64 + b : b * 64, S0, So);
        }
        __syncthreads();
    }
}

constexpr int NPH_LAYER = 10, NPHASES = 1 + DEPTH * NPH_LAYER + 1;
struct Args { const float* in[26]; float* out; unsigned char* ws; int ph_lo, ph_hi; };
static_assert(sizeof(Args) == 26 * 8 + 8 + 8 + 8, "Args has no padding");

__global__ void __launch_bounds__(512, 2) trunk_fwd(Args args) {
    extern __shared__ __attribute__((aligned(16))) unsigned char lds_raw[];
    Ctx F;
    F.lds = (LAS unsigned char*)lds_raw; F.ws = args.ws; F.in = args.in; F.out = args.out;
    F.tid = threadIdx.x; F.lane = F.tid & 63; F.wave = __builtin_amdgcn_readfirstlane(F.tid >> 6); F.G = gridDim.x; F.bid = blockIdx.x;
    volatile LAS unsigned* MISC = (volatile LAS unsigned*)(F.lds + MISC_OFF);
    if (F.tid < 64) MISC[F.tid] = 0u;
    __syncthreads();
    gu32* ctl = (gu32*)(F.ws + WS_CTL);
#if MK_PER_PHASE
#define GRID_BAR() do { } while (0)
#else
    XcdBarrier bar = xcd_barrier_post((unsigned*)(ctl + CW_BAR), MISC + 8);
#define GRID_BAR() xcd_barrier(bar)
#endif
#define LAUNDER() do { unsigned char* w_ = args.ws; float* o_ = args.out; int b_ = blockIdx.x, g_ = gridDim.x; asm volatile("" : "+s"(w_), "+s"(o_), "+s"(b_), "+s"(g_)); F.ws = w_; F.out = o_; F.bid = b_; F.G = g_; } while (0)
    const int lo = args.ph_lo, hi = args.ph_hi;
#ifndef PH_MASK
#define PH_MASK 0xFFFFu
#endif
#define IN(k) (lo <= (k) && (k) < hi)
#define EN(j) ((PH_MASK >> (j)) & 1u)
#ifndef DUP_MASK
#define DUP_MASK 0x0u
#endif
#define DUP(j) ((int)((DUP_MASK >> (j)) & 1u))
#define BOTH(k) (IN(k) && IN((k) + 1))
    if (EN(10) && IN(0)) { for (int rep_ = 0; rep_ <= DUP(10); ++rep_) { LAUNDER(); p0_prologue(F); if (rep_ < DUP(10) || BOTH(0)) GRID_BAR(); } }
    for (int l = 0; l < DEPTH; ++l) {
        const int pb = 1 + NPH_LAYER * l;
        { int t_ = threadIdx.x; asm volatile("" : "+v"(t_)); F.tid = t_; F.lane = t_ & 63; F.wave = __builtin_amdgcn_readfirstlane(t_ >> 6); }
        { unsigned char* w_ = args.ws; float* o_ = args.out; asm volatile("" : "+s"(w_), "+s"(o_)); F.ws = w_; F.out = o_; }
        unsigned char* wl = F.ws + WS_W + (size_t)l * W_LAYER;
        const float* modl = (const float*)(F.ws + WS_MOD) + (size_t)l * 12 * MODW;
        if (EN(0) && IN(pb + 0)) { for (int rep_ = 0; rep_ <= DUP(0); ++rep_) { LAUNDER(); norm_phase(F, F.in[11] + (size_t)l * D, modl, 0, D); if (rep_ < DUP(0) || BOTH(pb + 0)) GRID_BAR(); } }
        if (EN(1) && IN(pb + 1)) { for (int rep_ = 0; rep_ <= DUP(1); ++rep_) { LAUNDER();
            pg8::Gemm gm{(const pg8::bf16_t*)(F.ws + WS_H), (const pg8::bf16_t*)(wl + W_WIN), MP, NINP, D}; pg8::SplitOrder S; S.init(MPR, NINP, D, 1, F.G, F.bid);
            pg8::EpiZ E{(pg8::bf16_t*)(F.ws + WS_Z), (const float*)(F.ws + WS_BIN) + (size_t)l * NINP, (float*)(F.ws + WS_G)};
            pg8::gemm_phase<pg8::EpiZ, pg8::SplitOrder, true, true>(F.lds + RING_OFF, gm, S, E);
            if (rep_ < DUP(1) || BOTH(pb + 1)) GRID_BAR();
        } }
        if (EN(2) && IN(pb + 2)) { for (int rep_ = 0; rep_ <= DUP(2); ++rep_) { LAUNDER(); prep_phase(F, l); if (rep_ < DUP(2) || BOTH(pb + 2)) GRID_BAR(); } }
        if (EN(3) && IN(pb + 3)) { for (int rep_ = 0; rep_ <= DUP(3); ++rep_) { LAUNDER(); scan_phase(F, l); if (rep_ < DUP(3) || BOTH(pb + 3)) GRID_BAR(); } }
        if (EN(4) && IN(pb + 4)) { for (int rep_ = 0; rep_ <= DUP(4); ++rep_) { LAUNDER(); headnorm_phase(F, l); if (rep_ < DUP(4) || BOTH(pb + 4)) GRID_BAR(); } }
        if (EN(5) && IN(pb + 5)) { for (int rep_ = 0; rep_ <= DUP(5); ++rep_) { LAUNDER();
            { pg8::Gemm gm{(const pg8::bf16_t*)(F.ws + WS_KA), (const pg8::bf16_t*)(wl + W_WBB), MP, D, D}; pg8::SplitOrder S; S.init(MPR, D, D, 1, F.G, F.bid);
              pg8::EpiGateTmp E{(const pg8::bf16_t*)(F.ws + WS_Z) + ZGB, (float*)(F.ws + WS_HA)};
              pg8::gemm_phase<pg8::EpiGateTmp, pg8::SplitOrder, true, true>(F.lds + RING_OFF, gm, S, E); }
            VM_WAIT(); __syncthreads();
            { pg8::Gemm gm{(const pg8::bf16_t*)(F.ws + WS_QA), (const pg8::bf16_t*)(wl + W_WBA), MP, D, D}; pg8::SplitOrder S; S.init(MPR, D, D, 1, F.G, F.bid);
              pg8::EpiMerge E{(const pg8::bf16_t*)(F.ws + WS_Z) + ZGA, (const float*)(F.ws + WS_HA), (pg8::bf16_t*)(F.ws + WS_QB)};
              pg8::gemm_phase<pg8::EpiMerge, pg8::SplitOrder, true, true>(F.lds + RING_OFF, gm, S, E); }
            if (rep_ < DUP(5) || BOTH(pb + 5)) GRID_BAR();
        } }
        if (EN(6) && IN(pb + 6)) { for (int rep_ = 0; rep_ <= DUP(6); ++rep_) { LAUNDER();
            pg8::Gemm gm{(const pg8::bf16_t*)(F.ws + WS_QB), (const pg8::bf16_t*)(wl + W_WO), MP, D, D}; pg8::SplitOrder S; S.init(MPR, D, D, 4, F.G, F.bid);
            pg8::EpiResid E{(float*)(F.ws + WS_X), modl + 2 * D};
            pg8::gemm_phase<pg8::EpiResid, pg8::SplitOrder, true, true>(F.lds + RING_OFF, gm, S, E);
            if (rep_ < DUP(6) || BOTH(pb + 6)) GRID_BAR();
        } }
        if (EN(7) && IN(pb + 7)) { for (int rep_ = 0; rep_ <= DUP(7); ++rep_) { LAUNDER(); norm_phase(F, F.in[12] + (size_t)l * D, modl, 3 * D, 4 * D); if (rep_ < DUP(7) || BOTH(pb + 7)) GRID_BAR(); } }
        if (EN(8) && IN(pb + 8)) { for (int rep_ = 0; rep_ <= DUP(8); ++rep_) { LAUNDER();
            pg8::Gemm gm{(const pg8::bf16_t*)(F.ws + WS_H), (const pg8::bf16_t*)(wl + W_WUP), MP, DFF, D}; pg8::SplitOrder S; S.init(MPR, DFF, D, 1, F.G, F.bid);
            pg8::EpiRelu2 E{(pg8::bf16_t*)(F.ws + WS_Z), DFF};
            pg8::gemm_phase<pg8::EpiRelu2, pg8::SplitOrder, true, true>(F.lds + RING_OFF, gm, S, E);
            if (rep_ < DUP(8) || BOTH(pb + 8)) GRID_BAR();
        } }
        if (EN(9) && IN(pb + 9)) { for (int rep_ = 0; rep_ <= DUP(9); ++rep_) { LAUNDER();
            pg8::Gemm gm{(const pg8::bf16_t*)(F.ws + WS_Z), (const pg8::bf16_t*)(wl + W_WDN), MP, D, DFF}; pg8::SplitOrder S; S.init(MPR, D, DFF, 16, F.G, F.bid);
            pg8::EpiResid E{(float*)(F.ws + WS_X), modl + 5 * D};
            pg8::gemm_phase<pg8::EpiResid, pg8::SplitOrder, true, true>(F.lds + RING_OFF, gm, S, E);
            if (rep_ < DUP(9) || BOTH(pb + 9)) GRID_BAR();
        } }
    }
    if (EN(11) && IN(NPHASES - 1)) final_norm_phase(F);
#undef IN
#undef BOTH
}

extern "C" void kernel_launch(void* const* d_in, const int* in_sizes, int n_in, void* d_out, int out_size, void* d_ws, size_t ws_size, hipStream_t stream) {
    static int grid = 0;
    if (grid == 0) {
        if (n_in != 26 || (size_t)out_size != O_END || ws_size < WS_END) { fprintf(stderr, "kernel_launch: shape mismatch: n_in %d out %d (want %zu) ws %zu (want %zu)\n", n_in, out_size, (size_t)O_END, ws_size, (size_t)WS_END); grid = -1; return; }
        int dev = 0, cus = 0, per_cu = 0;
        if (hipGetDevice(&dev) != hipSuccess || hipDeviceGetAttribute(&cus, hipDeviceAttributeMultiprocessorCount, dev) != hipSuccess) { grid = -1; return; }
        if (hipFuncSetAttribute((const void*)trunk_fwd, hipFuncAttributeMaxDynamicSharedMemorySize, LDS_BYTES) != hipSuccess) { fprintf(stderr, "kernel_launch: hipFuncSetAttribute failed\n"); grid = -1; return; }
        if (hipOccupancyMaxActiveBlocksPerMultiprocessor(&per_cu, (const void*)trunk_fwd, 512, LDS_BYTES) != hipSuccess || per_cu < 1) fprintf(stderr, "kernel_launch: occupancy query says %d\n", per_cu);
        (void)hipGetLastError();
        grid = cus;
    }
    if (grid < 0) return;
    (void)in_sizes;
    if (hipMemsetAsync((char*)d_ws + WS_CTL, 0, CTL_ZERO_BYTES, stream) != hipSuccess) { fprintf(stderr, "kernel_launch: memset failed\n"); return; }
    Args a{};
    for (int i = 0; i < 26; ++i) a.in[i] = (const float*)d_in[i];
    a.out = (float*)d_out; a.ws = (unsigned char*)d_ws;
#if MK_PER_PHASE
    for (int p = 0; p < NPHASES; ++p) { a.ph_lo = p; a.ph_hi = p + 1; hipLaunchKernelGGL(trunk_fwd, dim3(grid), dim3(512), LDS_BYTES, stream, a); }
#else
    a.ph_lo = 0; a.ph_hi = NPHASES;
    hipLaunchKernelGGL(trunk_fwd, dim3(grid), dim3(512), LDS_BYTES, stream, a);
#endif
    const hipError_t le = hipPeekAtLastError();
    if (le != hipSuccess) fprintf(stderr, "kernel_launch: launch failed: %s\n", hipGetErrorName(le));
}
```

Baseline: 14.73 ms.

## Batch epilogue loads, split weight transpose, skip masked HGRN MFMAs, add probes

Several unrelated edits land at once. The GEMM epilogues for gate, merge and residual now issue their global loads in batches before computing, to raise memory-level parallelism, and the residual epilogue reads x from a separate source so layer 0 can read the input directly. The weight-transpose pass is split into decode, load and store steps, the HGRN V transpose store is rewritten with packed 32-bit LDS writes, and causally masked QK MFMA tiles are skipped. It also makes the swizzle group width a parameter (4 for the down projection) and adds probe-only code behind macros. Together these change register pressure and global access patterns in several phases.

```diff
diff --git a/kernel.hip b/kernel.hip
--- a/kernel.hip
+++ b/kernel.hip
@@ -33,13 +33,13 @@
 };
 
 struct SplitOrder {
-    int nM, nN, nwg, G, c, S, ntK;
-    __device__ __forceinline__ void init(int Mfull, int N, int K, int S_, int G_, int c_) { nM = Mfull / BM; nN = N / BM; nwg = nM * nN; G = G_; c = c_; S = S_; ntK = K / BK; }
+    int nM, nN, nwg, G, c, S, ntK, wgm;
+    __device__ __forceinline__ void init(int Mfull, int N, int K, int S_, int G_, int c_, int wgm_ = WGM) { nM = Mfull / BM; nN = N / BM; nwg = nM * nN; G = G_; c = c_; S = S_; ntK = K / BK; wgm = wgm_; }
     __device__ __forceinline__ bool next(int i, Unit& u) const {
         const long L = (long)i * G + c; const bool full = L < nwg; const int j = full ? 0 : (int)(L - nwg);
         if (!full && j >= nN * S) return false;
         int wgid = full ? (int)L : 0; { const int q = nwg / NXCD, r = nwg % NXCD, xcd = wgid % NXCD, off = wgid / NXCD; wgid = (xcd < r ? xcd * (q + 1) : r * (q + 1) + (xcd - r) * q) + off; }
-        const int nig = WGM * nN, gid = wgid / nig, fm = gid * WGM, gsz = (nM - fm) < WGM ? (nM - fm) : WGM;
+        const int nig = wgm * nN, gid = wgid / nig, fm = gid * wgm, gsz = (nM - fm) < wgm ? (nM - fm) : wgm;
         const int pm_f = fm + ((wgid % nig) % gsz), pn_f = (wgid % nig) / gsz;
         const int nts = ntK / S;
         const int pm = full ? pm_f : nM, pn = full ? pn_f : (j % nN), k0 = full ? 0 : (j / nN) * nts, nt = full ? ntK : nts, half = full ? 0 : 1;
@@ -108,10 +108,15 @@
         const bool has_next = S.next(ui + 1, nxt);
         const char* nA = has_next ? (const char*)g.A + (size_t)nxt.pm * tstep + (size_t)nxt.k0 * kstep : cA; const char* nB = has_next ? (const char*)g.Bt + (size_t)nxt.pn * tstep + (size_t)nxt.k0 * kstep : cB;
         const int nt = cur.nt; const bool fullrows = (cur.half == 0);
+#ifdef PROBE_KTWICE
+        _Pragma("nounroll") for (int pass_ = 0; pass_ < 2; ++pass_) { const char* nA_ = pass_ == 0 ? cA : nA; const char* nB_ = pass_ == 0 ? cB : nB;
+#else
+        { const char* nA_ = nA; const char* nB_ = nB;
+#endif
         for (int t = 0; t < nt; t += 2) {
             const bool last = (t == nt - 2);
             const char* a1 = cA + (size_t)(t + 1) * kstep;
-            const char* a2 = last ? nA : cA + (size_t)(t + 2) * kstep; const char* b2 = last ? nB : cB + (size_t)(t + 2) * kstep;
+            const char* a2 = last ? nA_ : cA + (size_t)(t + 2) * kstep; const char* b2 = last ? nB_ : cB + (size_t)(t + 2) * kstep;
             const char* a3 = a2 + kstep; const char* b3 = b2 + kstep;
             if (last && has_next) S.a_ready(nxt);
             if constexpr (SP2) {
@@ -142,8 +147,16 @@
             PG8_WAIT_V(6); PG8_BAR; if (fullrows) PG8_MMA(1, 1, At, B1); PG8_BAR;
             }
         }
+        }
+#ifdef PROBE_KTWICE
+        _Pragma("unroll") for (int a_ = 0; a_ < 2; ++a_) _Pragma("unroll") for (int b_ = 0; b_ < 2; ++b_) _Pragma("unroll") for (int m_ = 0; m_ < 4; ++m_) _Pragma("unroll") for (int n_ = 0; n_ < 2; ++n_) acc[a_][b_][m_][n_] = acc[a_][b_][m_][n_] * 0.5f;
+#endif
         if constexpr (ALIGN_EPI) { if (wr == 0) PG8_BAR; }
-        if constexpr (!Epi::AFTER_DRAIN) { E(acc, cur, wr, wc, fr, fq); S.done(cur); }
+        if constexpr (!Epi::AFTER_DRAIN) { E(acc, cur, wr, wc, fr, fq);
+#ifdef PROBE_EPI_TWICE
+            if constexpr (Epi::IDEMPOTENT) { asm volatile("" ::: "memory"); E(acc, cur, wr, wc, fr, fq); }
+#endif
+            S.done(cur); }
         if (!has_next) break;
 #pragma unroll
         for (int a = 0; a < 2; ++a)
@@ -195,14 +208,15 @@
     f[4] = __uint_as_float(w.z << 16); f[5] = __uint_as_float(w.z & 0xffff0000u); f[6] = __uint_as_float(w.w << 16); f[7] = __uint_as_float(w.w & 0xffff0000u);
 }
 struct EpiZ {
-    static constexpr bool PERM = true, AFTER_DRAIN = false;
+    static constexpr bool PERM = true, AFTER_DRAIN = false, IDEMPOTENT = true;
     bf16_t* Z; const float* bias; float* G;
     __device__ __forceinline__ void operator()(const f32x4 (&acc)[2][2][4][2], const Unit& u, int wr, int wc, int fr, int fq) const {
         const int row0 = u.pm * BM + wr * 64 + fr, col0 = u.pn * BM + wc * 32 + 8 * fq;
         const bool gates = (u.pn == 80) && (wc == 0) && (fq < 2);
+        const f32x4 bb[2][2] = {{*(const f32x4*)(bias + col0), *(const f32x4*)(bias + col0 + 4)}, {*(const f32x4*)(bias + col0 + HALF), *(const f32x4*)(bias + col0 + HALF + 4)}};
 #pragma unroll
         for (int bj = 0; bj < 2; ++bj) {
-            const f32x4 b0 = *(const f32x4*)(bias + col0 + bj * HALF), b1 = *(const f32x4*)(bias + col0 + bj * HALF + 4);
+            const f32x4 b0 = bb[bj][0], b1 = bb[bj][1];
 #pragma unroll
             for (int ai = 0; ai < 2; ++ai)
 #pragma unroll
@@ -215,62 +229,96 @@
     }
 };
 struct EpiGateTmp {
-    static constexpr bool PERM = true, AFTER_DRAIN = false;
+    static constexpr bool PERM = true, AFTER_DRAIN = false, IDEMPOTENT = false;
     const bf16_t* Zg; float* T;
     __device__ __forceinline__ void operator()(const f32x4 (&acc)[2][2][4][2], const Unit& u, int wr, int wc, int fr, int fq) const {
         const int row0 = u.pm * BM + wr * 64 + fr, col0 = u.pn * BM + wc * 32 + 8 * fq;
 #pragma unroll
-        for (int ai = 0; ai < 2; ++ai)
+        for (int ai = 0; ai < 2; ++ai) {
+            u32x4 gz[4][2];
+#pragma unroll
+            for (int m = 0; m < 4; ++m)
+#pragma unroll
+                for (int bj = 0; bj < 2; ++bj) gz[m][bj] = *(const u32x4*)(Zg + (size_t)(row0 + ai * HALF + m * 16) * NINP + col0 + bj * HALF);
 #pragma unroll
             for (int m = 0; m < 4; ++m) { const int row = row0 + ai * HALF + m * 16;
 #pragma unroll
-                for (int bj = 0; bj < 2; ++bj) { const int c = col0 + bj * HALF; float gz[8]; unpack8(*(const u32x4*)(Zg + (size_t)row * NINP + c), gz);
+                for (int bj = 0; bj < 2; ++bj) { const int c = col0 + bj * HALF; float gf[8]; unpack8(gz[m][bj], gf);
                     f32x4 v0 = acc[ai][bj][m][0], v1 = acc[ai][bj][m][1];
 #pragma unroll
-                    for (int j = 0; j < 4; ++j) { v0[j] *= sigm(gz[j]); v1[j] *= sigm(gz[4 + j]); }
+                    for (int j = 0; j < 4; ++j) { v0[j] *= sigm(gf[j]); v1[j] *= sigm(gf[4 + j]); }
                     float* tp = T + (size_t)row * D + c; *(f32x4*)tp = v0; *(f32x4*)(tp + 4) = v1; } }
+            asm volatile("" ::: "memory");
+        }
     }
 };
 struct EpiMerge {
-    static constexpr bool PERM = true, AFTER_DRAIN = false;
+    static constexpr bool PERM = true, AFTER_DRAIN = false, IDEMPOTENT = false;
     const bf16_t* Zg; const float* T; bf16_t* O;
     __device__ __forceinline__ void operator()(const f32x4 (&acc)[2][2][4][2], const Unit& u, int wr, int wc, int fr, int fq) const {
         const int row0 = u.pm * BM + wr * 64 + fr, col0 = u.pn * BM + wc * 32 + 8 * fq;
 #pragma unroll
         for (int ai = 0; ai < 2; ++ai)
 #pragma unroll
-            for (int m = 0; m < 4; ++m) { const int row = row0 + ai * HALF + m * 16;
-#pragma unroll
-                for (int bj = 0; bj < 2; ++bj) { const int c = col0 + bj * HALF; float gz[8]; unpack8(*(const u32x4*)(Zg + (size_t)row * NINP + c), gz);
-                    const float* tp = T + (size_t)row * D + c; f32x4 v0 = *(const f32x4*)tp, v1 = *(const f32x4*)(tp + 4);
-#pragma unroll
-                    for (int j = 0; j < 4; ++j) { v0[j] += acc[ai][bj][m][0][j] * sigm(gz[j]); v1[j] += acc[ai][bj][m][1][j] * sigm(gz[4 + j]); }
-                    u32x4 w; w.x = cvt_pk_bf16(v0[0], v0[1]); w.y = cvt_pk_bf16(v0[2], v0[3]); w.z = cvt_pk_bf16(v1[0], v1[1]); w.w = cvt_pk_bf16(v1[2], v1[3]);
-                    *(u32x4*)(O + (size_t)row * D + c) = w; } }
+            for (int mp = 0; mp < 2; ++mp) {
+                u32x4 gz[2][2]; f32x4 t0[2][2], t1[2][2];
+#pragma unroll
+                for (int mm = 0; mm < 2; ++mm)
+#pragma unroll
+                    for (int bj = 0; bj < 2; ++bj) { const int row = row0 + ai * HALF + (2 * mp + mm) * 16, c = col0 + bj * HALF; gz[mm][bj] = *(const u32x4*)(Zg + (size_t)row * NINP + c);
+                        const float* tp = T + (size_t)row * D + c; t0[mm][bj] = *(const f32x4*)tp; t1[mm][bj] = *(const f32x4*)(tp + 4); }
+#pragma unroll
+                for (int mm = 0; mm < 2; ++mm)
+#pragma unroll
+                    for (int bj = 0; bj < 2; ++bj) { const int m = 2 * mp + mm, row = row0 + ai * HALF + m * 16, c = col0 + bj * HALF; float gf[8]; unpack8(gz[mm][bj], gf);
+                        f32x4 v0 = t0[mm][bj], v1 = t1[mm][bj];
+#pragma unroll
+                        for (int j = 0; j < 4; ++j) { v0[j] += acc[ai][bj][m][0][j] * sigm(gf[j]); v1[j] += acc[ai][bj][m][1][j] * sigm(gf[4 + j]); }
+                        u32x4 w; w.x = cvt_pk_bf16(v0[0], v0[1]); w.y = cvt_pk_bf16(v0[2], v0[3]); w.z = cvt_pk_bf16(v1[0], v1[1]); w.w = cvt_pk_bf16(v1[2], v1[3]);
+                        *(u32x4*)(O + (size_t)row * D + c) = w; }
+                asm volatile("" ::: "memory");
+            }
     }
 };
 struct EpiResid {
-    static constexpr bool PERM = false, AFTER_DRAIN = false;
-    float* X; const float* gate;
+    static constexpr bool PERM = false, AFTER_DRAIN = false, IDEMPOTENT = false;
+    float* X; const float* gate; const float* Xsrc;
     __device__ __forceinline__ void operator()(const f32x4 (&acc)[2][2][4][2], const Unit& u, int wr, int wc, int fr, int fq) const {
         const int row0 = u.pm * BM + wr * 64 + fr, col0 = u.pn * BM + wc * 32 + 4 * fq;
-#pragma unroll
-        for (int ai = 0; ai < 2; ++ai)
-#pragma unroll
-            for (int m = 0; m < 4; ++m) { const int row = row0 + ai * HALF + m * 16; const float* gp = gate + (size_t)row_batch(row) * MODW + col0; float* xp = X + (size_t)row * D + col0;
+        if (!u.half) {
+            const float* gp = gate + (size_t)row_batch(u.pm * BM) * MODW + col0;
+            const f32x4 gv[2][2] = {{*(const f32x4*)gp, *(const f32x4*)(gp + 16)}, {*(const f32x4*)(gp + HALF), *(const f32x4*)(gp + HALF + 16)}};
+#pragma unroll
+            for (int ai = 0; ai < 2; ++ai) {
+                f32x4 xv[4][2][2];
+#pragma unroll
+                for (int m = 0; m < 4; ++m)
+#pragma unroll
+                    for (int bj = 0; bj < 2; ++bj)
+#pragma unroll
+                        for (int n = 0; n < 2; ++n) xv[m][bj][n] = *(const f32x4*)(Xsrc + (size_t)(row0 + ai * HALF + m * 16) * D + col0 + bj * HALF + n * 16);
+#pragma unroll
+                for (int m = 0; m < 4; ++m)
+#pragma unroll
+                    for (int bj = 0; bj < 2; ++bj)
+#pragma unroll
+                        for (int n = 0; n < 2; ++n) *(f32x4*)(X + (size_t)(row0 + ai * HALF + m * 16) * D + col0 + bj * HALF + n * 16) = xv[m][bj][n] + gv[bj][n] * acc[ai][bj][m][n];
+                asm volatile("" ::: "memory");
+            }
+        } else {
+#pragma unroll
+            for (int m = 0; m < 4; ++m) { const int row = row0 + m * 16; const float* gp = gate + (size_t)row_batch(row) * MODW + col0; float* xp = X + (size_t)row * D + col0;
 #pragma unroll
                 for (int bj = 0; bj < 2; ++bj)
 #pragma unroll
-                    for (int n = 0; n < 2; ++n) { const int o = bj * HALF + n * 16; const f32x4 gv = *(const f32x4*)(gp + o);
-                        if (!u.half) { const f32x4 xv = *(const f32x4*)(xp + o); *(f32x4*)(xp + o) = xv + gv * acc[ai][bj][m][n]; }
-                        else if (ai == 0) { const f32x4 d = gv * acc[ai][bj][m][n];
-#pragma unroll
-                            for (int e = 0; e < 4; ++e) __hip_atomic_fetch_add(xp + o + e, d[e], __ATOMIC_RELAXED, __HIP_MEMORY_SCOPE_AGENT); } }
-                asm volatile("" ::: "memory"); }
+                    for (int n = 0; n < 2; ++n) { const int o = bj * HALF + n * 16; const f32x4 d = *(const f32x4*)(gp + o) * acc[0][bj][m][n];
+#pragma unroll
+                        for (int e = 0; e < 4; ++e) __hip_atomic_fetch_add(xp + o + e, d[e], __ATOMIC_RELAXED, __HIP_MEMORY_SCOPE_AGENT); } }
+        }
     }
 };
 struct EpiRelu2 {
-    static constexpr bool PERM = true, AFTER_DRAIN = false;
+    static constexpr bool PERM = true, AFTER_DRAIN = false, IDEMPOTENT = true;
     bf16_t* O; int ldc;
     __device__ __forceinline__ void operator()(const f32x4 (&acc)[2][2][4][2], const Unit& u, int wr, int wc, int fr, int fq) const {
         const int row0 = u.pm * BM + wr * 64 + fr, col0 = u.pn * BM + wc * 32 + 8 * fq;
@@ -418,19 +466,33 @@
 
 struct Ctx { LAS unsigned char* lds; unsigned char* ws; const float* const* in; float* out; int tid, lane, wave, G, bid; };
 
-DI void p0_transpose_item(const float* W, int K, int Nsrc, int Npad, bf16* WT, LAS float* scr, int item, int lane) {
-    const int nblk = Npad / 64, kb = item / nblk, nb = item % nblk, k0 = 64 * kb, n0 = 64 * nb;
-    const int nq = lane & 15, kr = lane >> 4; const int n = n0 + 4 * nq; const bool ok = n < Nsrc;
-    f32x4 v[16];
-#pragma unroll
-    for (int i = 0; i < 16; ++i) v[i] = ok ? *(const GAS f32x4*)(W + (size_t)(k0 + 4 * i + kr) * Nsrc + n) : (f32x4){0.f, 0.f, 0.f, 0.f};
+struct TItem { const float* W; bf16* WT; int K, Nsrc, k0, n0; };
+DI void p0_item_decode(const Ctx& F, int it, TItem& t) {
+    constexpr int I0 = 32 * (NINP / 64), I1 = 32 * 32, I4 = 32 * 128, I5 = 128 * 32, IL = I0 + 3 * I1 + I4 + I5;
+    const int l = it / IL; int r = it % IL; unsigned char* wl = F.ws + WS_W + (size_t)l * W_LAYER; const float* const* in = F.in;
+    const float* W; bf16* WT; int K, Nsrc, Npad;
+    if (r < I0) { W = in[13] + (size_t)l * D * NIN; WT = (bf16*)(wl + W_WIN); K = D; Nsrc = NIN; Npad = NINP; }
+    else if ((r -= I0) < I1) { W = in[20] + (size_t)l * D * D; WT = (bf16*)(wl + W_WBA); K = D; Nsrc = D; Npad = D; }
+    else if ((r -= I1) < I1) { W = in[21] + (size_t)l * D * D; WT = (bf16*)(wl + W_WBB); K = D; Nsrc = D; Npad = D; }
+    else if ((r -= I1) < I1) { W = in[22] + (size_t)l * D * D; WT = (bf16*)(wl + W_WO); K = D; Nsrc = D; Npad = D; }
+    else if ((r -= I1) < I4) { W = in[23] + (size_t)l * D * DFF; WT = (bf16*)(wl + W_WUP); K = D; Nsrc = DFF; Npad = DFF; }
+    else { r -= I4; W = in[24] + (size_t)l * DFF * D; WT = (bf16*)(wl + W_WDN); K = DFF; Nsrc = D; Npad = D; }
+    const int nblk = Npad / 64; t.W = W; t.WT = WT; t.K = K; t.Nsrc = Nsrc; t.k0 = 64 * (r / nblk); t.n0 = 64 * (r % nblk);
+}
+DI void p0_item_load(const TItem& t, int lane, f32x4 (&v)[16]) {
+    const int nq = lane & 15, kr = lane >> 4, n = t.n0 + 4 * nq; const bool ok = n < t.Nsrc;
+#pragma unroll
+    for (int i = 0; i < 16; ++i) v[i] = ok ? *(const GAS f32x4*)(t.W + (size_t)(t.k0 + 4 * i + kr) * t.Nsrc + n) : (f32x4){0.f, 0.f, 0.f, 0.f};
+}
+DI void p0_item_store(const TItem& t, int lane, const f32x4 (&v)[16], LAS float* scr) {
+    const int nq = lane & 15, kr = lane >> 4;
 #pragma unroll
     for (int i = 0; i < 16; ++i) { LAS float* s = scr + (4 * i + kr) * 65 + 4 * nq; s[0] = v[i].x; s[1] = v[i].y; s[2] = v[i].z; s[3] = v[i].w; }
     LDS_WAIT(); asm volatile("" ::: "memory");
 #pragma unroll
     for (int j = 0; j < 8; ++j) { const int pr = lane + 64 * j, nn = pr >> 3, c = pr & 7; const LAS float* s = scr + (8 * c) * 65 + nn;
-        u32x4 o; o.x = pk2(s[0 * 65], s[1 * 65]); o.y = pk2(s[2 * 65], s[3 * 65]); o.z = pk2(s[4 * 65], s[5 * 65]); o.w = pk2(s[6 * 65], s[7 * 65]);
-        *(GAS u32x4*)(WT + (size_t)(n0 + nn) * K + k0 + 8 * c) = o; }
+        u32x4 o; o.x = cvtpk(s[0 * 65], s[1 * 65]); o.y = cvtpk(s[2 * 65], s[3 * 65]); o.z = cvtpk(s[4 * 65], s[5 * 65]); o.w = cvtpk(s[6 * 65], s[7 * 65]);
+        *(GAS u32x4*)(t.WT + (size_t)(t.n0 + nn) * t.K + t.k0 + 8 * c) = o; }
     LDS_WAIT(); asm volatile("" ::: "memory");
 }
 
@@ -438,52 +500,56 @@
     const float* const* in = F.in;
     const int gw = F.bid * 8 + F.wave, NGW = F.G * 8;
     const int gt = F.bid * 512 + F.tid, NGT = F.G * 512;
-    {
-        LAS float* scr = (LAS float*)(F.lds + F.wave * 16640);
-        constexpr int I0 = 32 * (NINP / 64), I1 = 32 * 32, I4 = 32 * 128, I5 = 128 * 32, IL = I0 + 3 * I1 + I4 + I5;
-        for (int it = gw; it < DEPTH * IL; it += NGW) {
-            const int l = it / IL; int r = it % IL;
-            unsigned char* wl = F.ws + WS_W + (size_t)l * W_LAYER;
-            if (r < I0) { p0_transpose_item(in[13] + (size_t)l * D * NIN, D, NIN, NINP, (bf16*)(wl + W_WIN), scr, r, F.lane); continue; } r -= I0;
-            if (r < I1) { p0_transpose_item(in[20] + (size_t)l * D * D, D, D, D, (bf16*)(wl + W_WBA), scr, r, F.lane); continue; } r -= I1;
-            if (r < I1) { p0_transpose_item(in[21] + (size_t)l * D * D, D, D, D, (bf16*)(wl + W_WBB), scr, r, F.lane); continue; } r -= I1;
-            if (r < I1) { p0_transpose_item(in[22] + (size_t)l * D * D, D, D, D, (bf16*)(wl + W_WO), scr, r, F.lane); continue; } r -= I1;
-            if (r < I4) { p0_transpose_item(in[23] + (size_t)l * D * DFF, D, DFF, DFF, (bf16*)(wl + W_WUP), scr, r, F.lane); continue; } r -= I4;
-            p0_transpose_item(in[24] + (size_t)l * DFF * D, DFF, D, D, (bf16*)(wl + W_WDN), scr, r, F.lane);
-        }
-    }
-    __syncthreads();
     {
         LAS float* csT = (LAS float*)F.lds;
         LAS float* red = (LAS float*)(F.lds + 98304);
         for (int i = F.tid; i < 12 * D; i += 512) { const int r = i / D, k = i % D; const float c = r < 4 ? in[7][r * D + k] : in[8][(r - 4) * D + k]; csT[k * 12 + r] = c * sigm(c); }
         __syncthreads();
         float* MOD = (float*)(F.ws + WS_MOD);
-        for (int u = F.bid; u < DEPTH * (MODW / 64); u += F.G) {
-            const int l = u / (MODW / 64), j = (u % (MODW / 64)) * 64 + F.lane;
-            const float* wp = in[9] + (size_t)l * D * MODW + (size_t)(256 * F.wave) * MODW + j;
-            float acc[12];
-#pragma unroll
-            for (int r = 0; r < 12; ++r) acc[r] = 0.f;
-#pragma unroll 32
-            for (int k = 0; k < 256; ++k) { const float w = wp[(size_t)k * MODW]; const LAS f32x4* cp = (const LAS f32x4*)(csT + (256 * F.wave + k) * 12);
+        for (int u = F.bid; u < DEPTH * (MODW / 256); u += F.G) {
+            const int l = u / (MODW / 256), j0 = (u % (MODW / 256)) * 256;
+            const float* wp = in[9] + (size_t)l * D * MODW + (size_t)(256 * F.wave) * MODW + j0 + 4 * F.lane;
+            f32x4 acc[12];
+#pragma unroll
+            for (int r = 0; r < 12; ++r) acc[r] = (f32x4){0.f, 0.f, 0.f, 0.f};
+#pragma unroll 8
+            for (int k = 0; k < 256; ++k) { const f32x4 w = *(const GAS f32x4*)(wp + (size_t)k * MODW); const LAS f32x4* cp = (const LAS f32x4*)(csT + (256 * F.wave + k) * 12);
                 const f32x4 c0 = cp[0], c1 = cp[1], c2 = cp[2];
-                acc[0] += c0[0] * w; acc[1] += c0[1] * w; acc[2] += c0[2] * w; acc[3] += c0[3] * w; acc[4] += c1[0] * w; acc[5] += c1[1] * w; acc[6] += c1[2] * w; acc[7] += c1[3] * w;
-                acc[8] += c2[0] * w; acc[9] += c2[1] * w; acc[10] += c2[2] * w; acc[11] += c2[3] * w; }
-#pragma unroll
-            for (int r = 0; r < 12; ++r) red[(F.wave * 12 + r) * 64 + F.lane] = acc[r];
-            __syncthreads();
-            for (int i = F.tid; i < 12 * 64; i += 512) { const int r = i / 64, c = i % 64; float s = 0.f;
-#pragma unroll
-                for (int w = 0; w < 8; ++w) s += red[(w * 12 + r) * 64 + c];
-                const int jj = (u % (MODW / 64)) * 64 + c; MOD[((size_t)l * 12 + r) * MODW + jj] = s + in[10][(size_t)l * MODW + jj]; }
-            __syncthreads();
+                acc[0] += w * c0[0]; acc[1] += w * c0[1]; acc[2] += w * c0[2]; acc[3] += w * c0[3]; acc[4] += w * c1[0]; acc[5] += w * c1[1]; acc[6] += w * c1[2]; acc[7] += w * c1[3];
+                acc[8] += w * c2[0]; acc[9] += w * c2[1]; acc[10] += w * c2[2]; acc[11] += w * c2[3]; }
+#pragma unroll
+            for (int hf = 0; hf < 2; ++hf) {
+#pragma unroll
+                for (int r = 0; r < 6; ++r) *(LAS f32x4*)(red + ((F.wave * 6 + r) * 256 + 4 * F.lane)) = acc[6 * hf + r];
+                __syncthreads();
+                for (int i = F.tid; i < 6 * 256; i += 512) { const int r = i / 256, c = i % 256; float s = 0.f;
+#pragma unroll
+                    for (int w = 0; w < 8; ++w) s += red[(w * 6 + r) * 256 + c];
+                    MOD[((size_t)l * 12 + 6 * hf + r) * MODW + j0 + c] = s + in[10][(size_t)l * MODW + j0 + c]; }
+                __syncthreads();
+            }
         }
     }
     {
-        f32x4* X4 = (f32x4*)(F.ws + WS_X); const f32x4* xp = (const f32x4*)in[0]; const f32x4* xs = (const f32x4*)in[1];
-        const size_t n_p = (size_t)MPR * D / 4, n_s = (size_t)MS * D / 4, n_all = (size_t)MP * D / 4;
-        for (size_t i = gt; i < n_all; i += NGT) X4[i] = i < n_p ? xp[i] : (i < n_p + n_s ? xs[i - n_p] : (f32x4){0.f, 0.f, 0.f, 0.f});
+        LAS float* scr = (LAS float*)(F.lds + F.wave * 16640);
+        constexpr int IL = 32 * (NINP / 64) + 3 * 32 * 32 + 32 * 128 + 128 * 32, NIT = DEPTH * IL;
+        f32x4 va[16], vb[16]; TItem ta, tb;
+        int it = gw;
+        if (it < NIT) { p0_item_decode(F, it, ta); p0_item_load(ta, F.lane, va); }
+        while (it < NIT) {
+            const int itn = it + NGW;
+            if (itn < NIT) { p0_item_decode(F, itn, tb); p0_item_load(tb, F.lane, vb); }
+            p0_item_store(ta, F.lane, va, scr);
+            it = itn; if (it >= NIT) break;
+            const int itn2 = it + NGW;
+            if (itn2 < NIT) { p0_item_decode(F, itn2, ta); p0_item_load(ta, F.lane, va); }
+            p0_item_store(tb, F.lane, vb, scr);
+            it = itn2;
+        }
+    }
+    {
+        f32x4* Xs = (f32x4*)(F.ws + WS_X) + (size_t)MPR * D / 4; const f32x4* xs = (const f32x4*)in[1];
+        for (size_t i = gt; i < (size_t)MS * D / 4; i += NGT) Xs[i] = xs[i];
         const size_t pad0 = (size_t)M * D * 2 / 16, pad1 = (size_t)MP * D * 2 / 16;
         u32x4* h4 = (u32x4*)(F.ws + WS_H); u32x4* a4 = (u32x4*)(F.ws + WS_QA); u32x4* b4 = (u32x4*)(F.ws + WS_KA);
         for (size_t i = pad0 + gt; i < pad1; i += NGT) { const u32x4 z = {0u, 0u, 0u, 0u}; h4[i] = z; a4[i] = z; b4[i] = z; }
@@ -504,11 +570,11 @@
     }
 }
 
-DI void norm_phase(const Ctx& F, const float* gain, const float* modl  , int sh_off, int sc_off) {
+DI void norm_phase(const Ctx& F, const float* gain, const float* modl  , int sh_off, int sc_off, const float* Xp  ) {
     const int gw = F.bid * 8 + F.wave, NGW = F.G * 8;
     const float* X = (const float*)(F.ws + WS_X); bf16* H = (bf16*)(F.ws + WS_H);
     for (int row = gw; row < M; row += NGW) {
-        const GAS f32x4* xr = (const GAS f32x4*)(X + (size_t)row * D) + F.lane;
+        const GAS f32x4* xr = (const GAS f32x4*)((row < MPR ? Xp : X) + (size_t)row * D) + F.lane;
         f32x4 v[8]; float ss = 0.f;
 #pragma unroll
         for (int j = 0; j < 8; ++j) { v[j] = xr[64 * j]; ss += (v[j].x * v[j].x + v[j].y * v[j].y) + (v[j].z * v[j].z + v[j].w * v[j].w); }
@@ -682,6 +748,19 @@
     return r;
 }
 #define LBAR() do { asm volatile("s_waitcnt lgkmcnt(0)" ::: "memory"); __builtin_amdgcn_s_barrier(); asm volatile("" ::: "memory"); } while (0)
+#ifndef PROBE_ST
+#define PROBE_ST 1
+#endif
+#ifndef PROBE_S2
+#define PROBE_S2 1
+#endif
+#ifndef PROBE_S3
+#define PROBE_S3 1
+#endif
+#ifndef PROBE_S4
+#define PROBE_S4 1
+#endif
+#define PROBE_LOOP(n) int reps_ = (n); asm volatile("" : "+s"(reps_)); _Pragma("nounroll") for (int rp_ = 0; rp_ < reps_; ++rp_)
 #define MFMA16(a, b, c) __builtin_amdgcn_mfma_f32_16x16x32_bf16((a), (b), (c), 0, 0, 0)
 
 DI void mlstm_unit(LAS unsigned char* lds, const bf16* QA, const bf16* KA, const bf16* Z, const float* GP, bf16* HA,
@@ -702,12 +781,13 @@
     float m_prev = m0p ? *m0p : 0.f;
     for (int i = tid; i < 16 * 72; i += 512) { const int rr = 64 + i / 72, cc = i % 72;
         *(LAS unsigned short*)(VT + rr * LVB + cc * 2) = (rr == 64 && cc < 64) ? (unsigned short)0x3F80 : (unsigned short)0; *(LAS unsigned short*)(VW + rr * LVB + cc * 2) = 0; }
-    u32x4 pq[4], pk[4], pv; f32x4 pg0, pg1;
+    u32x4 pq[4], pk[4]; u32x2 pva, pvb; f32x4 pg0, pg1;
 #define ML_PREFETCH(c) do { const int r0_ = row0 + 64 * (c); \
         _Pragma("unroll") for (int i = 0; i < 4; ++i) { const int idx = tid + 512 * i, rr = idx >> 5, sg = idx & 31; \
             if (rr < Tv) { pq[i] = *(const GAS u32x4*)(QA + (size_t)(r0_ + rr) * D + 256 * h + 8 * sg); pk[i] = *(const GAS u32x4*)(KA + (size_t)(r0_ + rr) * D + 256 * h + 8 * sg); } \
             else { pq[i] = (u32x4){0u, 0u, 0u, 0u}; pk[i] = (u32x4){0u, 0u, 0u, 0u}; } } \
-        { const int rr = tid >> 3, sg = tid & 7; pv = rr < Tv ? *(const GAS u32x4*)(Z + (size_t)(r0_ + rr) * NINP + ZVA + 256 * h + 64 * vs + 8 * sg) : (u32x4){0u, 0u, 0u, 0u}; } \
+        { const int fp = tid & 31, vq = tid >> 5; const bf16* vp_ = Z + (size_t)(r0_ + 2 * fp) * NINP + ZVA + 256 * h + 64 * vs + 4 * vq; \
+          pva = 2 * fp < Tv ? *(const GAS u32x2*)vp_ : (u32x2){0u, 0u}; pvb = 2 * fp + 1 < Tv ? *(const GAS u32x2*)(vp_ + NINP) : (u32x2){0u, 0u}; } \
         if (lane < Tv) { const float* gp_ = GP + ((size_t)(r0_ + lane) * 8 + h) * 8; pg0 = *(const GAS f32x4*)gp_; pg1 = *(const GAS f32x4*)(gp_ + 4); } \
         else { pg0 = (f32x4){0.f, -1e30f, 0.f, 1.f}; pg1 = (f32x4){0.f, 0.f, 0.f, 0.f}; } } while (0)
     ML_PREFETCH(0);
@@ -715,28 +795,35 @@
         const int r0 = row0 + 64 * c;
         const float gx = pg0[0], gy = pg0[1], winter = pg0[2], enm = pg0[3], wlast = pg1[0];
         const float m_last = __shfl(pg1[1], Tv - 1), decay = __shfl(winter, Tv - 1);
+        { PROBE_LOOP(PROBE_ST) { asm volatile("" ::: "memory");
 #pragma unroll
         for (int i = 0; i < 4; ++i) { const int idx = tid + 512 * i, rr = idx >> 5, sg = idx & 31; *(LAS u32x4*)(Qs + rr * LQB + sg * 16) = pq[i]; *(LAS u32x4*)(Ks + rr * LQB + sg * 16) = pk[i]; }
-        { const int rr = tid >> 3, sg = tid & 7; const float wl = __shfl(wlast, rr); float vv[8]; pg8::unpack8(pv, vv);
-#pragma unroll
-          for (int j = 0; j < 8; j += 2) { const unsigned raw = (j == 0 ? pv.x : j == 2 ? pv.y : j == 4 ? pv.z : pv.w), sc = cvtpk(vv[j] * wl, vv[j + 1] * wl);
-            *(LAS unsigned short*)(VT + (8 * sg + j) * LVB + rr * 2) = (unsigned short)(raw & 0xffffu); *(LAS unsigned short*)(VT + (8 * sg + j + 1) * LVB + rr * 2) = (unsigned short)(raw >> 16);
-            *(LAS unsigned short*)(VW + (8 * sg + j) * LVB + rr * 2) = (unsigned short)(sc & 0xffffu); *(LAS unsigned short*)(VW + (8 * sg + j + 1) * LVB + rr * 2) = (unsigned short)(sc >> 16); } }
+        {
+          const int fp = tid & 31, vq = tid >> 5; const float wa = __shfl(wlast, 2 * fp), wb = __shfl(wlast, 2 * fp + 1);
+          const unsigned a0 = pva.x, a1 = pva.y, b0 = pvb.x, b1 = pvb.y;
+          const unsigned r0w = (a0 & 0xffffu) | (b0 << 16), r1w = (a0 >> 16) | (b0 & 0xffff0000u), r2w = (a1 & 0xffffu) | (b1 << 16), r3w = (a1 >> 16) | (b1 & 0xffff0000u);
+          const unsigned s0w = cvtpk(__uint_as_float(a0 << 16) * wa, __uint_as_float(b0 << 16) * wb), s1w = cvtpk(__uint_as_float(a0 & 0xffff0000u) * wa, __uint_as_float(b0 & 0xffff0000u) * wb);
+          const unsigned s2w = cvtpk(__uint_as_float(a1 << 16) * wa, __uint_as_float(b1 << 16) * wb), s3w = cvtpk(__uint_as_float(a1 & 0xffff0000u) * wa, __uint_as_float(b1 & 0xffff0000u) * wb);
+          LAS unsigned char* vt = VT + (4 * vq) * LVB + 4 * fp; LAS unsigned char* vw = VW + (4 * vq) * LVB + 4 * fp;
+          *(LAS unsigned*)(vt) = r0w; *(LAS unsigned*)(vt + LVB) = r1w; *(LAS unsigned*)(vt + 2 * LVB) = r2w; *(LAS unsigned*)(vt + 3 * LVB) = r3w;
+          *(LAS unsigned*)(vw) = s0w; *(LAS unsigned*)(vw + LVB) = s1w; *(LAS unsigned*)(vw + 2 * LVB) = s2w; *(LAS unsigned*)(vw + 3 * LVB) = s3w; }
         if (W == 0) *(LAS unsigned short*)(VW + 64 * LVB + lane * 2) = (unsigned short)(cvtpk(wlast, wlast) & 0xffffu);
 #pragma unroll
         for (int di = 0; di < 2; ++di)
 #pragma unroll
             for (int vi = 0; vi < 5; ++vi) { u32x2 w; w.x = cvtpk(cacc[di][vi][0], cacc[di][vi][1]); w.y = cvtpk(cacc[di][vi][2], cacc[di][vi][3]);
                 *(LAS u32x2*)(CTs + (16 * vi + li) * LQB + (16 * (2 * W + di) + 4 * g) * 2) = w; }
+        } }
         LBAR();
         if (c + 1 < nchunk) ML_PREFETCH(c + 1);
-        {
+        { PROBE_LOOP(PROBE_S2)
+        { asm volatile("" ::: "memory");
             const int tt = W & 3, sh = W >> 2;
             f32x4 sacc[2] = {{0.f, 0.f, 0.f, 0.f}, {0.f, 0.f, 0.f, 0.f}};
 #pragma unroll
             for (int kk = 0; kk < 8; ++kk) { const bf16x8 bq = frag(Qs, 16 * tt + li, LQB, 64 * kk + 16 * g);
 #pragma unroll
-                for (int i = 0; i < 2; ++i) { const bf16x8 ak = frag(Ks, 16 * (2 * sh + i) + li, LQB, 64 * kk + 16 * g); sacc[i] = MFMA16(ak, bq, sacc[i]); } }
+                for (int i = 0; i < 2; ++i) if (2 * sh + i <= tt) { const bf16x8 ak = frag(Ks, 16 * (2 * sh + i) + li, LQB, 64 * kk + 16 * g); sacc[i] = MFMA16(ak, bq, sacc[i]); } }
             const int t = 16 * tt + li; const float xt = __shfl(gx, t);
 #pragma unroll
             for (int i = 0; i < 2; ++i) { float p[4];
@@ -744,9 +831,10 @@
                 for (int r = 0; r < 4; ++r) { const int s = 16 * (2 * sh + i) + 4 * g + r; const float ys = __shfl(gy, s);
                     p[r] = (s <= t) ? sacc[i][r] * __expf(xt + ys) : 0.f; }
                 u32x2 w; w.x = cvtpk(p[0], p[1]); w.y = cvtpk(p[2], p[3]); *(LAS u32x2*)(Ps + t * LVB + (16 * (2 * sh + i) + 4 * g) * 2) = w; }
-        }
+        } }
         LBAR();
-        {
+        { PROBE_LOOP(PROBE_S3)
+        { asm volatile("" ::: "memory");
             const int tt = W & 3, vh = W >> 2; const int vt0 = 2 * vh, vt1 = 2 * vh + 1;
             f32x4 a1[3], a2[3];
 #pragma unroll
@@ -764,7 +852,7 @@
                 const float o2 = a1[2][r] + wi * a2[2][r]; const float qn = __shfl(o2, lane & 48); const float inv = __builtin_amdgcn_rcpf(fmaxf(fabsf(qn), en));
                 const unsigned hw = cvtpk((a1[0][r] + wi * a2[0][r]) * inv, (a1[1][r] + wi * a2[1][r]) * inv);
                 *(LAS unsigned short*)(Hs + t * LVB + (16 * vt0 + li) * 2) = (unsigned short)(hw & 0xffffu); *(LAS unsigned short*)(Hs + t * LVB + (16 * vt1 + li) * 2) = (unsigned short)(hw >> 16); }
-        }
+        } }
 #pragma unroll
         for (int di = 0; di < 2; ++di)
 #pragma unroll
@@ -777,6 +865,23 @@
             for (int vi = 0; vi < 5; ++vi) { const bf16x8 bv = frag(VW, 16 * vi + li, LVB, 64 * kk + 16 * g);
 #pragma unroll
                 for (int di = 0; di < 2; ++di) cacc[di][vi] = MFMA16(ak[di], bv, cacc[di][vi]); } }
+        if (PROBE_S4 > 1) { PROBE_LOOP(PROBE_S4 - 1) { asm volatile("" ::: "memory"); f32x4 dacc[2][5];
+#pragma unroll
+            for (int di = 0; di < 2; ++di)
+#pragma unroll
+                for (int vi = 0; vi < 5; ++vi) dacc[di][vi] = (f32x4){0.f, 0.f, 0.f, 0.f};
+#pragma unroll
+            for (int kk = 0; kk < 2; ++kk) { bf16x8 ak[2];
+#pragma unroll
+                for (int di = 0; di < 2; ++di) ak[di] = frag_t(Ks, 32 * kk + 8 * g, LQB, 16 * (2 * W + di) + li);
+#pragma unroll
+                for (int vi = 0; vi < 5; ++vi) { const bf16x8 bv = frag(VW, 16 * vi + li, LVB, 64 * kk + 16 * g);
+#pragma unroll
+                    for (int di = 0; di < 2; ++di) dacc[di][vi] = MFMA16(ak[di], bv, dacc[di][vi]); } }
+#pragma unroll
+            for (int di = 0; di < 2; ++di)
+#pragma unroll
+                for (int vi = 0; vi < 5; ++vi) asm volatile("" :: "v"(dacc[di][vi])); } }
         m_prev = m_last;
         LBAR();
         { const int rr = tid >> 3, sg = tid & 7; if (rr < Tv) *(GAS u32x4*)(HA + (size_t)(r0 + rr) * D + 256 * h + 64 * vs + 8 * sg) = *(const LAS u32x4*)(Hs + rr * LVB + sg * 16); }
@@ -802,12 +907,13 @@
     for (int vi = 0; vi < 4; ++vi)
 #pragma unroll
         for (int r = 0; r < 4; ++r) sacc[vi][r] = S0 ? S0[(size_t)(16 * W + 4 * g + r) * 128 + 64 * vs + 16 * vi + li] : 0.f;
-    u32x4 pq[2], pk[2], pv; f32x4 pe1, pe2;
+    u32x4 pq[2], pk[2]; u32x2 pva, pvb; f32x4 pe1, pe2;
 #define HG_PREFETCH(c) do { const int r0_ = row0 + 64 * (c); \
         _Pragma("unroll") for (int i = 0; i < 2; ++i) { const int idx = tid + 512 * i, rr = idx >> 4, sg = idx & 15; \
             if (rr < Tv) { pq[i] = *(const GAS u32x4*)(QB + (size_t)(r0_ + rr) * D + 128 * h + 8 * sg); pk[i] = *(const GAS u32x4*)(KB + (size_t)(r0_ + rr) * D + 128 * h + 8 * sg); } \
             else { pq[i] = (u32x4){0u, 0u, 0u, 0u}; pk[i] = (u32x4){0u, 0u, 0u, 0u}; } } \
-        { const int rr = tid >> 3, sg = tid & 7; pv = rr < Tv ? *(const GAS u32x4*)(Z + (size_t)(r0_ + rr) * NINP + ZIB + 128 * h + 64 * vs + 8 * sg) : (u32x4){0u, 0u, 0u, 0u}; } \
+        { const int fp = tid & 31, vq = tid >> 5; const bf16* vp_ = Z + (size_t)(r0_ + 2 * fp) * NINP + ZIB + 128 * h + 64 * vs + 4 * vq; \
+          pva = 2 * fp < Tv ? *(const GAS u32x2*)vp_ : (u32x2){0u, 0u}; pvb = 2 * fp + 1 < Tv ? *(const GAS u32x2*)(vp_ + NINP) : (u32x2){0u, 0u}; } \
         pe1 = *(const GAS f32x4*)(E1 + (size_t)(ci0 + (c)) * 2048 + 128 * h + 16 * W + 4 * g); pe2 = *(const GAS f32x4*)(E2 + (size_t)(ci0 + (c)) * 2048 + 128 * h + 16 * W + 4 * g); } while (0)
     HG_PREFETCH(0);
     for (int c = 0; c < nchunk; ++c) {
@@ -818,9 +924,8 @@
         for (int vi = 0; vi < 4; ++vi) smid[vi] = sacc[vi] * pe1;
 #pragma unroll
         for (int i = 0; i < 2; ++i) { const int idx = tid + 512 * i, rr = idx >> 4, sg = idx & 15; *(LAS u32x4*)(Qs + rr * LHB + sg * 16) = pq[i]; *(LAS u32x4*)(Ks + rr * LHB + sg * 16) = pk[i]; }
-        { const int rr = tid >> 3, sg = tid & 7; const unsigned wv[4] = {pv.x, pv.y, pv.z, pv.w};
-#pragma unroll
-          for (int j = 0; j < 8; ++j) *(LAS unsigned short*)(VT + (8 * sg + j) * LVB + rr * 2) = (unsigned short)((j & 1) ? (wv[j >> 1] >> 16) : (wv[j >> 1] & 0xffffu)); }
+        { const int fp = tid & 31, vq = tid >> 5; const unsigned a0 = pva.x, a1 = pva.y, b0 = pvb.x, b1 = pvb.y; LAS unsigned char* vt = VT + (4 * vq) * LVB + 4 * fp;
+          *(LAS unsigned*)(vt) = (a0 & 0xffffu) | (b0 << 16); *(LAS unsigned*)(vt + LVB) = (a0 >> 16) | (b0 & 0xffff0000u); *(LAS unsigned*)(vt + 2 * LVB) = (a1 & 0xffffu) | (b1 << 16); *(LAS unsigned*)(vt + 3 * LVB) = (a1 >> 16) | (b1 & 0xffff0000u); }
 #pragma unroll
         for (int vi = 0; vi < 4; ++vi) { u32x2 w; w.x = cvtpk(smid[vi][0], smid[vi][1]); w.y = cvtpk(smid[vi][2], smid[vi][3]); *(LAS u32x2*)(STs + (16 * vi + li) * LHB + (16 * W + 4 * g) * 2) = w; }
         LBAR();
@@ -831,7 +936,7 @@
 #pragma unroll
             for (int kk = 0; kk < 4; ++kk) { const bf16x8 bq = frag(Qs, 16 * tt + li, LHB, 64 * kk + 16 * g);
 #pragma unroll
-                for (int i = 0; i < 2; ++i) a[i] = MFMA16(frag(Ks, 16 * (2 * sh + i) + li, LHB, 64 * kk + 16 * g), bq, a[i]); }
+                for (int i = 0; i < 2; ++i) if (2 * sh + i <= tt) a[i] = MFMA16(frag(Ks, 16 * (2 * sh + i) + li, LHB, 64 * kk + 16 * g), bq, a[i]); }
             const int t = 16 * tt + li;
 #pragma unroll
             for (int i = 0; i < 2; ++i) { float p[4];
@@ -937,7 +1042,7 @@
         { unsigned char* w_ = args.ws; float* o_ = args.out; asm volatile("" : "+s"(w_), "+s"(o_)); F.ws = w_; F.out = o_; }
         unsigned char* wl = F.ws + WS_W + (size_t)l * W_LAYER;
         const float* modl = (const float*)(F.ws + WS_MOD) + (size_t)l * 12 * MODW;
-        if (EN(0) && IN(pb + 0)) { for (int rep_ = 0; rep_ <= DUP(0); ++rep_) { LAUNDER(); norm_phase(F, F.in[11] + (size_t)l * D, modl, 0, D); if (rep_ < DUP(0) || BOTH(pb + 0)) GRID_BAR(); } }
+        if (EN(0) && IN(pb + 0)) { for (int rep_ = 0; rep_ <= DUP(0); ++rep_) { LAUNDER(); norm_phase(F, F.in[11] + (size_t)l * D, modl, 0, D, l == 0 ? F.in[0] : (const float*)(F.ws + WS_X)); if (rep_ < DUP(0) || BOTH(pb + 0)) GRID_BAR(); } }
         if (EN(1) && IN(pb + 1)) { for (int rep_ = 0; rep_ <= DUP(1); ++rep_) { LAUNDER();
             pg8::Gemm gm{(const pg8::bf16_t*)(F.ws + WS_H), (const pg8::bf16_t*)(wl + W_WIN), MP, NINP, D}; pg8::SplitOrder S; S.init(MPR, NINP, D, 1, F.G, F.bid);
             pg8::EpiZ E{(pg8::bf16_t*)(F.ws + WS_Z), (const float*)(F.ws + WS_BIN) + (size_t)l * NINP, (float*)(F.ws + WS_G)};
@@ -959,11 +1064,11 @@
         } }
         if (EN(6) && IN(pb + 6)) { for (int rep_ = 0; rep_ <= DUP(6); ++rep_) { LAUNDER();
             pg8::Gemm gm{(const pg8::bf16_t*)(F.ws + WS_QB), (const pg8::bf16_t*)(wl + W_WO), MP, D, D}; pg8::SplitOrder S; S.init(MPR, D, D, 4, F.G, F.bid);
-            pg8::EpiResid E{(float*)(F.ws + WS_X), modl + 2 * D};
+            pg8::EpiResid E{(float*)(F.ws + (rep_ < DUP(6) ? WS_HB : WS_X)), modl + 2 * D, l == 0 ? F.in[0] : (const float*)(F.ws + WS_X)};
             pg8::gemm_phase<pg8::EpiResid, pg8::SplitOrder, true, true>(F.lds + RING_OFF, gm, S, E);
             if (rep_ < DUP(6) || BOTH(pb + 6)) GRID_BAR();
         } }
-        if (EN(7) && IN(pb + 7)) { for (int rep_ = 0; rep_ <= DUP(7); ++rep_) { LAUNDER(); norm_phase(F, F.in[12] + (size_t)l * D, modl, 3 * D, 4 * D); if (rep_ < DUP(7) || BOTH(pb + 7)) GRID_BAR(); } }
+        if (EN(7) && IN(pb + 7)) { for (int rep_ = 0; rep_ <= DUP(7); ++rep_) { LAUNDER(); norm_phase(F, F.in[12] + (size_t)l * D, modl, 3 * D, 4 * D, (const float*)(F.ws + WS_X)); if (rep_ < DUP(7) || BOTH(pb + 7)) GRID_BAR(); } }
         if (EN(8) && IN(pb + 8)) { for (int rep_ = 0; rep_ <= DUP(8); ++rep_) { LAUNDER();
             pg8::Gemm gm{(const pg8::bf16_t*)(F.ws + WS_H), (const pg8::bf16_t*)(wl + W_WUP), MP, DFF, D}; pg8::SplitOrder S; S.init(MPR, DFF, D, 1, F.G, F.bid);
             pg8::EpiRelu2 E{(pg8::bf16_t*)(F.ws + WS_Z), DFF};
@@ -971,8 +1076,8 @@
             if (rep_ < DUP(8) || BOTH(pb + 8)) GRID_BAR();
         } }
         if (EN(9) && IN(pb + 9)) { for (int rep_ = 0; rep_ <= DUP(9); ++rep_) { LAUNDER();
-            pg8::Gemm gm{(const pg8::bf16_t*)(F.ws + WS_Z), (const pg8::bf16_t*)(wl + W_WDN), MP, D, DFF}; pg8::SplitOrder S; S.init(MPR, D, DFF, 16, F.G, F.bid);
-            pg8::EpiResid E{(float*)(F.ws + WS_X), modl + 5 * D};
+            pg8::Gemm gm{(const pg8::bf16_t*)(F.ws + WS_Z), (const pg8::bf16_t*)(wl + W_WDN), MP, D, DFF}; pg8::SplitOrder S; S.init(MPR, D, DFF, 16, F.G, F.bid, 4);
+            pg8::EpiResid E{(float*)(F.ws + (rep_ < DUP(9) ? WS_HB : WS_X)), modl + 5 * D, (const float*)(F.ws + WS_X)};
             pg8::gemm_phase<pg8::EpiResid, pg8::SplitOrder, true, true>(F.lds + RING_OFF, gm, S, E);
             if (rep_ < DUP(9) || BOTH(pb + 9)) GRID_BAR();
         } }
```

Measured after the change: 14.36 ms. 1.03x faster.
